# Optimization experiments

Hardware: AMD Instinct MI355X
Metric: run time of the kernel (lower is better)

The kernel has to match this reference:

```python
"""Hybrid parallel-branch decoder block (1 layer).

Residual stream x: (BATCH, SEQ, D_MODEL) float32; positions: (BATCH, SEQ) int32.
Layer:  h = RMSNorm(x)
        z = h @ W_in  -> [pool channels | q | k | v | gate_pool | gate_attn]
        a = multi-scale causal pooling mixer (4 groups, windows 2/4/8/16, pool - x,
            per-group linear map, per-channel scale)            -> D_MODEL wide
        b = sliding-window GQA (window 128, QK-norm, partial rotary, learned sinks)
                                                                -> D_MODEL wide
        x = x + W_out (sigmoid(gate_pool) * a + sigmoid(gate_attn) * b)
        x = x + ConvGLU-FFN(RMSNorm(x))   (up-proj -> causal depthwise conv w=3 -> SiLU gate -> down)
Output: (BATCH, SEQ, D_MODEL).
"""
import jax, jax.numpy as jnp
from jax import lax

D_MODEL = 1024
BATCH = 8
SEQ = 4096
DEPTH = 1

POOL_WINDOWS = (2, 4, 8, 16)
N_POOL_GROUPS = len(POOL_WINDOWS)
POOL_WIDTH = D_MODEL
POOL_GROUP = POOL_WIDTH // N_POOL_GROUPS
HEAD_DIM = 64
N_Q_HEADS = D_MODEL // HEAD_DIM
N_KV_HEADS = 2
GQA_GROUP = N_Q_HEADS // N_KV_HEADS
WINDOW = 128
BLOCK = 128
ROPE_DIM = HEAD_DIM // 4
ROPE_THETA = 500000.0
Q_WIDTH = N_Q_HEADS * HEAD_DIM
KV_WIDTH = N_KV_HEADS * HEAD_DIM
D_FF = 2816
CONV_WIDTH = 3
EPS = 1e-6
IN_WIDTH = POOL_WIDTH + Q_WIDTH + 2 * KV_WIDTH + 2 * D_MODEL


def rmsnorm(x, g):
    xf = x.astype(jnp.float32)
    r = lax.rsqrt(jnp.mean(xf * xf, axis=-1, keepdims=True) + EPS)
    return (xf * r * g.astype(jnp.float32)).astype(x.dtype)


def partial_rope(x, positions):
    half = ROPE_DIM // 2
    inv_freq = ROPE_THETA ** (-jnp.arange(0, ROPE_DIM, 2, dtype=jnp.float32) / ROPE_DIM)
    ang = positions.astype(jnp.float32)[..., None] * inv_freq
    cos = jnp.cos(ang)[:, :, None, :]
    sin = jnp.sin(ang)[:, :, None, :]
    xf = x.astype(jnp.float32)
    x1, x2, xp = xf[..., :half], xf[..., half:ROPE_DIM], xf[..., ROPE_DIM:]
    out = jnp.concatenate([x1 * cos - x2 * sin, x2 * cos + x1 * sin, xp], axis=-1)
    return out.astype(x.dtype)


def pool_mixer(u, w_pool, pool_scale):
    B, S, _ = u.shape
    ug = u.reshape(B, S, N_POOL_GROUPS, POOL_GROUP).astype(jnp.float32)
    cs = jnp.cumsum(ug, axis=1)
    t = jnp.arange(S, dtype=jnp.float32)
    pooled = []
    for g, w in enumerate(POOL_WINDOWS):
        csg = cs[:, :, g]
        shifted = jnp.pad(csg, ((0, 0), (w, 0), (0, 0)))[:, :S]
        count = jnp.minimum(t + 1.0, float(w))[None, :, None]
        pooled.append((csg - shifted) / count)
    pooled = jnp.stack(pooled, axis=2) - ug
    mixed = jnp.einsum('bsgc,gcd->bsgd', pooled.astype(u.dtype), w_pool)
    return mixed.reshape(B, S, POOL_WIDTH) * pool_scale


def swa_sink_attention(q, k, v, sinks):
    B, S = q.shape[0], q.shape[1]
    nb = S // BLOCK
    qb = q.reshape(B, nb, BLOCK, N_KV_HEADS, GQA_GROUP, HEAD_DIM)

    def band(t):
        tb = t.reshape(B, nb, BLOCK, N_KV_HEADS, HEAD_DIM)
        prev = jnp.pad(tb, ((0, 0), (1, 0), (0, 0), (0, 0), (0, 0)))[:, :-1]
        return jnp.concatenate([prev, tb], axis=2)

    kb, vb = band(k), band(v)
    s = jnp.einsum('bnqhgd,bnkhd->bhgnqk', qb, kb,
                   preferred_element_type=jnp.float32)
    q_pos = jnp.arange(BLOCK)[:, None] + BLOCK
    k_pos = jnp.arange(2 * BLOCK)[None, :]
    rel_ok = (k_pos <= q_pos) & (q_pos - k_pos < WINDOW)
    blk_ok = (jnp.arange(nb)[:, None, None] > 0) | (k_pos[None] >= BLOCK)
    mask = rel_ok[None] & blk_ok
    s = jnp.where(mask, s, -jnp.inf)
    sink = sinks.astype(jnp.float32).reshape(1, N_KV_HEADS, GQA_GROUP, 1, 1, 1)
    m = jnp.maximum(jnp.max(s, axis=-1, keepdims=True), sink)
    p = jnp.exp(s - m)
    denom = jnp.sum(p, axis=-1, keepdims=True) + jnp.exp(sink - m)
    probs = (p / denom).astype(v.dtype)
    out = jnp.einsum('bhgnqk,bnkhd->bnqhgd', probs, vb)
    return out.reshape(B, S, Q_WIDTH)


def causal_depthwise_conv(u, w, b):
    S = u.shape[1]
    up = jnp.pad(u, ((0, 0), (CONV_WIDTH - 1, 0), (0, 0)))
    y = b
    for j in range(CONV_WIDTH):
        y = y + w[j] * up[:, j:j + S]
    return y


def setup_inputs(seed: int = 0) -> dict:
    key = jax.random.key(seed)
    ks = jax.random.split(key, 18)
    f32 = jnp.float32
    nrm = lambda k, shape, s: jax.random.normal(k, shape, f32) * s
    x = jax.random.normal(ks[0], (BATCH, SEQ, D_MODEL), f32)
    offsets = jax.random.randint(ks[1], (BATCH, 1), 0, 1024, dtype=jnp.int32)
    positions = offsets + jnp.arange(SEQ, dtype=jnp.int32)[None, :]
    return {
        "x": x,
        "positions": positions,
        "attn_norm": 1.0 + nrm(ks[2], (DEPTH, D_MODEL), 0.05),
        "w_in": nrm(ks[3], (DEPTH, D_MODEL, IN_WIDTH), D_MODEL ** -0.5),
        "b_gate": nrm(ks[4], (DEPTH, 2 * D_MODEL), 0.1),
        "w_pool": nrm(ks[5], (DEPTH, N_POOL_GROUPS, POOL_GROUP, POOL_GROUP), POOL_GROUP ** -0.5),
        "pool_scale": 1.0 + nrm(ks[6], (DEPTH, POOL_WIDTH), 0.1),
        "q_norm": 1.0 + nrm(ks[7], (DEPTH, HEAD_DIM), 0.05),
        "k_norm": 1.0 + nrm(ks[8], (DEPTH, HEAD_DIM), 0.05),
        "sinks": nrm(ks[9], (DEPTH, N_Q_HEADS), 0.5),
        "w_out": nrm(ks[10], (DEPTH, D_MODEL, D_MODEL), D_MODEL ** -0.5),
        "ffn_norm": 1.0 + nrm(ks[11], (DEPTH, D_MODEL), 0.05),
        "w_up": nrm(ks[12], (DEPTH, D_MODEL, 2 * D_FF), D_MODEL ** -0.5),
        "conv_w": nrm(ks[13], (DEPTH, CONV_WIDTH, 2 * D_FF), CONV_WIDTH ** -0.5),
        "conv_b": nrm(ks[14], (DEPTH, 2 * D_FF), 0.02),
        "w_down": nrm(ks[15], (DEPTH, D_FF, D_MODEL), D_FF ** -0.5),
    }


def reference(x, positions, attn_norm, w_in, b_gate, w_pool, pool_scale, q_norm, k_norm,
              sinks, w_out, ffn_norm, w_up, conv_w, conv_b, w_down):
    B, S, _ = x.shape
    scale = HEAD_DIM ** -0.5
    for l in range(DEPTH):
        h = rmsnorm(x, attn_norm[l])
        z = h @ w_in[l]
        o1 = POOL_WIDTH
        o2 = o1 + Q_WIDTH
        o3 = o2 + KV_WIDTH
        o4 = o3 + KV_WIDTH
        u_pool = z[..., :o1]
        q = z[..., o1:o2].reshape(B, S, N_Q_HEADS, HEAD_DIM)
        k = z[..., o2:o3].reshape(B, S, N_KV_HEADS, HEAD_DIM)
        v = z[..., o3:o4].reshape(B, S, N_KV_HEADS, HEAD_DIM)
        gates = jax.nn.sigmoid((z[..., o4:] + b_gate[l]).astype(jnp.float32)).astype(x.dtype)
        g_pool, g_attn = gates[..., :D_MODEL], gates[..., D_MODEL:]

        a = pool_mixer(u_pool, w_pool[l], pool_scale[l])

        q = partial_rope(rmsnorm(q, q_norm[l]), positions) * scale
        k = partial_rope(rmsnorm(k, k_norm[l]), positions)
        b = swa_sink_attention(q, k, v, sinks[l])

        x = x + (g_pool * a + g_attn * b) @ w_out[l]

        h = rmsnorm(x, ffn_norm[l])
        up = causal_depthwise_conv(h @ w_up[l], conv_w[l], conv_b[l])
        gate, val = up[..., :D_FF], up[..., D_FF:]
        x = x + (jax.nn.silu(gate) * val) @ w_down[l]
    return x
```

## Files before the change

kernel.hip:

```cpp
#include <hip/hip_runtime.h>
#include <cstdio>
#include <cstdint>
#include <cmath>

#ifndef MK_N_LAUNCHES
#define MK_N_LAUNCHES 1
#endif

constexpr int DM = 1024, NBATCH = 8, SEQ = 4096, M = NBATCH * SEQ;
constexpr int NIN = 4352, DFF = 2816, NUP = 2 * DFF;
constexpr int ZQ = 1024, ZK = 2048, ZV = 2176, ZG = 2304;
constexpr float EPS = 1e-6f, LOG2E = 1.4426950408889634f;

#define GAS __attribute__((address_space(1)))
#define LAS __attribute__((address_space(3)))
typedef unsigned short bf16_t;
typedef unsigned v4u __attribute__((ext_vector_type(4)));
typedef float f32x4 __attribute__((ext_vector_type(4)));
typedef short bf16x8 __attribute__((ext_vector_type(8)));
typedef GAS unsigned gu32;
#define RLX_AGENT __ATOMIC_RELAXED, __HIP_MEMORY_SCOPE_AGENT
#define LDS_WAIT() asm volatile("s_waitcnt lgkmcnt(0)" ::: "memory")
#define VM_WAIT() asm volatile("s_waitcnt vmcnt(0)" ::: "memory")

__device__ __forceinline__ unsigned f2bf(float f) { unsigned u = __builtin_bit_cast(unsigned, f); return (u + 0x7fffu + ((u >> 16) & 1u)) >> 16; }
typedef float f32x2_t __attribute__((ext_vector_type(2))); typedef __bf16 bf16x2_t __attribute__((ext_vector_type(2)));
__device__ __forceinline__ unsigned pk2(float lo, float hi) { f32x2_t v = {lo, hi}; bf16x2_t b = __builtin_convertvector(v, bf16x2_t); return __builtin_bit_cast(unsigned, b); }
__device__ __forceinline__ float bflo(unsigned w) { return __uint_as_float(w << 16); }
__device__ __forceinline__ float bfhi(unsigned w) { return __uint_as_float(w & 0xffff0000u); }
__device__ __forceinline__ void unpack8(const v4u w, float (&f)[8]) { f[0] = bflo(w.x); f[1] = bfhi(w.x); f[2] = bflo(w.y); f[3] = bfhi(w.y); f[4] = bflo(w.z); f[5] = bfhi(w.z); f[6] = bflo(w.w); f[7] = bfhi(w.w); }
__device__ __forceinline__ v4u pack8(const float (&f)[8]) { v4u w; w.x = pk2(f[0], f[1]); w.y = pk2(f[2], f[3]); w.z = pk2(f[4], f[5]); w.w = pk2(f[6], f[7]); return w; }
__device__ __forceinline__ float sigmoidf_(float x) { return __builtin_amdgcn_rcpf(1.f + __builtin_amdgcn_exp2f(-x * LOG2E)); }

namespace pg8 {
constexpr int BM = 256, BK = 64, HALF = 128, HTB = HALF * BK * 2, STAGE_BYTES = 8 * HTB, NXCD = 8, WGM = 8;
__host__ __device__ __forceinline__ int lds_byte(int r, int c) { const int st = (r >> 4) * 2 + (c >> 5), rr = r & 15, cc = c & 31, ob = rr * 64 + cc * 2; return st * 1024 + (ob ^ (((ob >> 9) & 1) << 5)); }
__host__ __device__ __forceinline__ void stage_rc(int b, int& R, int& C) { const int st = b / 1024, sb = b % 1024, swz = sb ^ (((sb >> 9) & 1) << 5); R = (st >> 1) * 16 + swz / 64; C = (st & 1) * 32 + (swz % 64) / 2; }
__host__ __device__ __forceinline__ int perm32(int rho) { const int n = rho >> 4, i = rho & 15; return 8 * (i >> 2) + 4 * n + (i & 3); }

struct Unit { const char* a; const char* b; int pm, pn; };
struct Gemm { int lda, ldb, K; size_t hstepA, hstepB; };

struct TileOrder {
    int nM, nN, nwg, G, c; const char* A; const char* B; size_t sA, sB, sApn;
    __device__ void init(int nM_, int nN_, int G_, int c_, const void* A_, const void* B_, size_t sA_, size_t sB_, size_t sApn_) { nM = nM_; nN = nN_; nwg = nM * nN; G = G_; c = c_; A = (const char*)A_; B = (const char*)B_; sA = sA_; sB = sB_; sApn = sApn_; }
    __device__ bool next(int i, Unit& u) const {
        const long L = (long)i * G + c; if (L >= nwg) return false;
        int wgid = (int)L; { const int q = nwg / NXCD, r = nwg % NXCD, xcd = wgid % NXCD, off = wgid / NXCD; wgid = (xcd < r ? xcd * (q + 1) : r * (q + 1) + (xcd - r) * q) + off; }
        const int nig = WGM * nN, gid = wgid / nig, fm = gid * WGM, gsz = (nM - fm) < WGM ? (nM - fm) : WGM;
        u.pm = fm + ((wgid % nig) % gsz); u.pn = (wgid % nig) / gsz;
        u.a = A + (size_t)u.pm * sA + (size_t)u.pn * sApn; u.b = B + (size_t)u.pn * sB; return true;
    }
};

template <int BMODE> __device__ __forceinline__ int mapB(int R) { return BMODE == 1 ? ((R & ~31) + perm32(R & 31)) : (BMODE == 2 ? (64 * (R >> 5) + perm32(R & 31)) : R); }
template <int AMODE> __device__ __forceinline__ int mapA(int R) { return AMODE == 1 ? (128 * (R >> 6) + 8 * (R & 15) + ((R >> 4) & 3)) : R; }

template <class Epi, class Sched, bool ALIGN_EPI>
__device__ __forceinline__ void gemm_phase(LAS unsigned char* lds, const Gemm g, const Sched& S, const Epi& E) {
    const int tid = threadIdx.x, wid = __builtin_amdgcn_readfirstlane(tid >> 6), lane = tid & 63, wr = wid >> 2, wc = wid & 3, fr = lane & 15, fq = lane >> 4;
    const int nt = g.K / BK;
    unsigned voffA[2], voffB[2];
#pragma unroll
    for (int i = 0; i < 2; ++i) { int R, C; stage_rc(tid * 16 + i * 8192, R, C); const int Rb = mapB<Epi::BMODE>(R);
        voffA[i] = (unsigned)(mapA<Epi::AMODE>(R) * g.lda + C) * 2u; voffB[i] = (unsigned)(Rb * g.ldb + C) * 2u; }
    const size_t kstep = (size_t)(BK * 2);
    const size_t hstepA = g.hstepA, hstepB = g.hstepB;
    const unsigned ldsw = (unsigned)wid * 1024u;
    const int aoff = lds_byte(wr * 64 + fr, fq * 8), boff = lds_byte(wc * 32 + fr, fq * 8);
#define PG8_SA(b, h) (((b) * 2 + (h)) * HTB)
#define PG8_SB(b, h) ((4 + (b) * 2 + (h)) * HTB)
#define PG8_STAGE(bufoff, gbase, voff) do { _Pragma("unroll") for (int _i = 0; _i < 2; ++_i) \
        __builtin_amdgcn_global_load_lds((const unsigned*)((const char*)(gbase) + (voff)[_i]), (LAS unsigned*)(lds + (bufoff) + ldsw + _i * 8192), 16, 0, 0); } while (0)
#define PG8_LDA(dst, b, h) do { _Pragma("unroll") for (int m = 0; m < 4; ++m) _Pragma("unroll") for (int k = 0; k < 2; ++k) dst[m][k] = *(const LAS bf16x8*)(lds + PG8_SA(b, h) + aoff + m * 2048 + k * 1024); } while (0)
#define PG8_LDB(dst, b, h) do { _Pragma("unroll") for (int n = 0; n < 2; ++n) _Pragma("unroll") for (int k = 0; k < 2; ++k) dst[n][k] = *(const LAS bf16x8*)(lds + PG8_SB(b, h) + boff + n * 2048 + k * 1024); } while (0)
#define PG8_MMA(ai, bj, At, Bt) do { __builtin_amdgcn_s_setprio(1); _Pragma("unroll") for (int m = 0; m < 4; ++m) _Pragma("unroll") for (int n = 0; n < 2; ++n) _Pragma("unroll") for (int k = 0; k < 2; ++k) \
        acc[ai][bj][m][n] = __builtin_amdgcn_mfma_f32_16x16x32_bf16(Bt[n][k], At[m][k], acc[ai][bj][m][n], 0, 0, 0); __builtin_amdgcn_s_setprio(0); } while (0)
#define PG8_WAIT_V(n) asm volatile("s_waitcnt vmcnt(" #n ")" ::: "memory")
#define PG8_WAIT_L(n) asm volatile("s_waitcnt lgkmcnt(" #n ")" ::: "memory")
#define PG8_BAR __builtin_amdgcn_s_barrier()
#define PG8_SCHED __builtin_amdgcn_sched_barrier(0)
    Unit cur, nxt; int ui = 0;
    if (!S.next(0, cur)) return;
    f32x4 acc[2][2][4][2];
#pragma unroll
    for (int a = 0; a < 2; ++a)
#pragma unroll
        for (int b = 0; b < 2; ++b)
#pragma unroll
            for (int m = 0; m < 4; ++m)
#pragma unroll
                for (int n = 0; n < 2; ++n) acc[a][b][m][n] = (f32x4){0.f, 0.f, 0.f, 0.f};
    bf16x8 At[4][2], B0[2][2], B1[2][2];
    const char* cA = cur.a; const char* cB = cur.b;
    PG8_STAGE(PG8_SB(0, 0), cB, voffB); PG8_STAGE(PG8_SB(0, 1), cB + hstepB, voffB); PG8_STAGE(PG8_SA(0, 0), cA, voffA); PG8_STAGE(PG8_SA(0, 1), cA + hstepA, voffA);
    if (wr == 1) PG8_BAR;
    PG8_WAIT_V(2); PG8_BAR;
    PG8_STAGE(PG8_SB(1, 0), cB + kstep, voffB); PG8_STAGE(PG8_SA(1, 0), cA + kstep, voffA); PG8_STAGE(PG8_SB(1, 1), cB + hstepB + kstep, voffB);
    PG8_WAIT_V(6); PG8_BAR;
    for (;;) {
        const bool has_next = S.next(ui + 1, nxt);
        const char* nA = has_next ? nxt.a : cA; const char* nB = has_next ? nxt.b : cB;
        for (int t = 0; t < nt; t += 2) {
            const bool last = (t == nt - 2);
            const char* a1 = cA + (size_t)(t + 1) * kstep;
            const char* a2 = last ? nA : cA + (size_t)(t + 2) * kstep; const char* b2 = last ? nB : cB + (size_t)(t + 2) * kstep;
            const char* a3 = a2 + kstep; const char* b3 = b2 + kstep;
            PG8_LDB(B0, 0, 0); PG8_LDB(B1, 0, 1); PG8_SCHED; PG8_LDA(At, 0, 0); PG8_STAGE(PG8_SA(1, 1), a1 + hstepA, voffA);
            PG8_WAIT_V(8); PG8_WAIT_L(0); PG8_BAR; PG8_MMA(0, 0, At, B0); PG8_MMA(0, 1, At, B1); PG8_BAR; PG8_SCHED;
            PG8_LDA(At, 0, 1); PG8_STAGE(PG8_SB(0, 0), b2, voffB); PG8_STAGE(PG8_SB(0, 1), b2 + hstepB, voffB); PG8_STAGE(PG8_SA(0, 0), a2, voffA);
            PG8_WAIT_V(8); PG8_WAIT_L(0); PG8_BAR; PG8_MMA(1, 0, At, B0); PG8_MMA(1, 1, At, B1); PG8_BAR; PG8_SCHED;
            PG8_LDB(B0, 1, 0); PG8_LDB(B1, 1, 1); PG8_SCHED; PG8_LDA(At, 1, 0); PG8_STAGE(PG8_SA(0, 1), a2 + hstepA, voffA);
            PG8_WAIT_V(8); PG8_WAIT_L(0); PG8_BAR; PG8_MMA(0, 0, At, B0); PG8_MMA(0, 1, At, B1); PG8_BAR; PG8_SCHED;
            PG8_LDA(At, 1, 1); PG8_STAGE(PG8_SB(1, 0), b3, voffB); PG8_STAGE(PG8_SB(1, 1), b3 + hstepB, voffB); PG8_STAGE(PG8_SA(1, 0), a3, voffA);
            PG8_WAIT_V(8); PG8_WAIT_L(0); PG8_BAR; PG8_MMA(1, 0, At, B0); PG8_MMA(1, 1, At, B1); PG8_BAR; PG8_SCHED;
        }
        if constexpr (ALIGN_EPI) { if (wr == 0) PG8_BAR; }
        E(acc, cur, wr, wc, fr, fq);
        if (!has_next) break;
#pragma unroll
        for (int a = 0; a < 2; ++a)
#pragma unroll
            for (int b = 0; b < 2; ++b)
#pragma unroll
                for (int m = 0; m < 4; ++m)
#pragma unroll
                    for (int n = 0; n < 2; ++n) acc[a][b][m][n] = (f32x4){0.f, 0.f, 0.f, 0.f};
        cur = nxt; cA = nA; cB = nB; ++ui;
        if constexpr (ALIGN_EPI) { if (wr == 1) PG8_BAR; }
    }
    PG8_WAIT_V(0);
    if constexpr (!ALIGN_EPI) { if (wr == 0) PG8_BAR; }
    PG8_BAR;
#undef PG8_SA
#undef PG8_SB
#undef PG8_STAGE
#undef PG8_LDA
#undef PG8_LDB
#undef PG8_MMA
#undef PG8_WAIT_V
#undef PG8_WAIT_L
#undef PG8_BAR
#undef PG8_SCHED
}

struct EpiIn {
    static constexpr int BMODE = 2, AMODE = 0;
    const float* r1; const float* qn; const float* kn; const float* bg; bf16_t* U; bf16_t* Q; bf16_t* Kb; bf16_t* Vb; bf16_t* G;
    __device__ __forceinline__ void operator()(const f32x4 (&acc)[2][2][4][2], const Unit& u, int wr, int wc, int fr, int fq) const {
        const int row0 = u.pm * BM + wr * 64 + fr, hc = wc * 64 + 8 * fq, pn = u.pn;
        int mode, ld, coloff; bf16_t* base; const float* par = nullptr; float qs = 1.f;
        if (pn < 4) { mode = 0; base = U; ld = DM; coloff = pn * 256 + hc; }
        else if (pn < 8) { mode = 1; base = Q; ld = DM; coloff = (pn - 4) * 256 + hc; par = qn + 8 * fq; qs = 0.125f * LOG2E; }
        else if (pn == 8) { if (wc < 2) { mode = 1; base = Kb; ld = 128; coloff = hc; par = kn + 8 * fq; } else { mode = 0; base = Vb; ld = 128; coloff = hc - 128; } }
        else { mode = 2; base = G; ld = 2 * DM; coloff = (pn - 9) * 256 + hc; par = bg + coloff; }
        float rs[8];
#pragma unroll
        for (int e = 0; e < 8; ++e) rs[e] = r1[row0 + (e >> 2) * HALF + (e & 3) * 16];
        f32x4 pv[2][2];
#pragma unroll
        for (int bj = 0; bj < 2; ++bj)
#pragma unroll
            for (int n = 0; n < 2; ++n) pv[bj][n] = par ? *(const f32x4*)(par + 32 * bj + 4 * n) : (f32x4){0.f, 0.f, 0.f, 0.f};
        asm volatile("" : "+v"(rs[0]), "+v"(rs[1]), "+v"(rs[2]), "+v"(rs[3]), "+v"(rs[4]), "+v"(rs[5]), "+v"(rs[6]), "+v"(rs[7]));
        asm volatile("" : "+v"(pv[0][0]), "+v"(pv[0][1]), "+v"(pv[1][0]), "+v"(pv[1][1]));
#pragma unroll
        for (int e = 0; e < 8; ++e) { const int ai = e >> 2, m = e & 3; const int row = row0 + ai * HALF + m * 16;
            f32x4 v[2][2];
#pragma unroll
            for (int bj = 0; bj < 2; ++bj)
#pragma unroll
                for (int n = 0; n < 2; ++n) v[bj][n] = acc[ai][bj][m][n] * rs[e];
            if (mode == 1) { float ss = 0.f;
#pragma unroll
                for (int bj = 0; bj < 2; ++bj)
#pragma unroll
                    for (int n = 0; n < 2; ++n) ss += (v[bj][n][0] * v[bj][n][0] + v[bj][n][1] * v[bj][n][1]) + (v[bj][n][2] * v[bj][n][2] + v[bj][n][3] * v[bj][n][3]);
                ss += __shfl_xor(ss, 16); ss += __shfl_xor(ss, 32);
                const float rr = qs / sqrtf(ss * (1.f / 64.f) + EPS);
#pragma unroll
                for (int bj = 0; bj < 2; ++bj)
#pragma unroll
                    for (int n = 0; n < 2; ++n) v[bj][n] = v[bj][n] * rr * pv[bj][n]; }
            else if (mode == 2) {
#pragma unroll
                for (int bj = 0; bj < 2; ++bj)
#pragma unroll
                    for (int n = 0; n < 2; ++n)
#pragma unroll
                        for (int j = 0; j < 4; ++j) v[bj][n][j] = sigmoidf_(v[bj][n][j] + pv[bj][n][j]); }
            bf16_t* rowp = base + (size_t)row * ld + coloff;
#pragma unroll
            for (int bj = 0; bj < 2; ++bj) { v4u w; w.x = pk2(v[bj][0][0], v[bj][0][1]); w.y = pk2(v[bj][0][2], v[bj][0][3]); w.z = pk2(v[bj][1][0], v[bj][1][1]); w.w = pk2(v[bj][1][2], v[bj][1][3]);
                *(v4u*)(rowp + 32 * bj) = w; } }
    }
};
struct EpiRes {
    static constexpr int BMODE = 0, AMODE = 0;
    const float* base; float* out; int ldc;
    __device__ __forceinline__ void operator()(const f32x4 (&acc)[2][2][4][2], const Unit& u, int wr, int wc, int fr, int fq) const {
        const int row0 = u.pm * BM + wr * 64 + fr, col0 = u.pn * BM + wc * 32 + 4 * fq;
#pragma unroll
        for (int ai = 0; ai < 2; ++ai) { f32x4 b[4][2][2];
#pragma unroll
            for (int m = 0; m < 4; ++m)
#pragma unroll
                for (int bj = 0; bj < 2; ++bj)
#pragma unroll
                    for (int n = 0; n < 2; ++n) b[m][bj][n] = *(const f32x4*)(base + (size_t)(row0 + ai * HALF + m * 16) * ldc + col0 + bj * HALF + n * 16);
#pragma unroll
            for (int m = 0; m < 4; ++m) asm volatile("" : "+v"(b[m][0][0]), "+v"(b[m][0][1]), "+v"(b[m][1][0]), "+v"(b[m][1][1]));
#pragma unroll
            for (int m = 0; m < 4; ++m)
#pragma unroll
                for (int bj = 0; bj < 2; ++bj)
#pragma unroll
                    for (int n = 0; n < 2; ++n) *(f32x4*)(out + (size_t)(row0 + ai * HALF + m * 16) * ldc + col0 + bj * HALF + n * 16) = b[m][bj][n] + acc[ai][bj][m][n];
            asm volatile("" ::: "memory"); }
    }
};
struct EpiMix {
    static constexpr int BMODE = 1, AMODE = 0;
    const bf16_t* G; const bf16_t* BO; bf16_t* MIX;
    __device__ __forceinline__ void operator()(const f32x4 (&acc)[2][2][4][2], const Unit& u, int wr, int wc, int fr, int fq) const {
        const int row0 = u.pm * BM + wr * 64 + fr, col0 = u.pn * BM + wc * 32 + 8 * fq;
#pragma unroll
        for (int ai = 0; ai < 2; ++ai)
#pragma unroll
            for (int mh = 0; mh < 2; ++mh) { v4u gp[2][2], ga[2][2], bo[2][2];
#pragma unroll
                for (int mm = 0; mm < 2; ++mm)
#pragma unroll
                    for (int bj = 0; bj < 2; ++bj) { const size_t row = (size_t)(row0 + ai * HALF + (2 * mh + mm) * 16); const int c = col0 + bj * HALF;
                        gp[mm][bj] = *(const v4u*)(G + row * (2 * DM) + c); ga[mm][bj] = *(const v4u*)(G + row * (2 * DM) + DM + c); bo[mm][bj] = *(const v4u*)(BO + row * DM + c); }
                asm volatile("" : "+v"(gp[0][0]), "+v"(gp[0][1]), "+v"(gp[1][0]), "+v"(gp[1][1]), "+v"(ga[0][0]), "+v"(ga[0][1]), "+v"(ga[1][0]), "+v"(ga[1][1]));
                asm volatile("" : "+v"(bo[0][0]), "+v"(bo[0][1]), "+v"(bo[1][0]), "+v"(bo[1][1]));
#pragma unroll
                for (int mm = 0; mm < 2; ++mm)
#pragma unroll
                    for (int bj = 0; bj < 2; ++bj) { const int m = 2 * mh + mm; const size_t row = (size_t)(row0 + ai * HALF + m * 16); const int c = col0 + bj * HALF;
                        float p[8], a[8], b[8], o[8]; unpack8(gp[mm][bj], p); unpack8(ga[mm][bj], a); unpack8(bo[mm][bj], b);
                        const f32x4 a0 = acc[ai][bj][m][0], a1 = acc[ai][bj][m][1];
#pragma unroll
                        for (int j = 0; j < 4; ++j) { o[j] = p[j] * a0[j] + a[j] * b[j]; o[4 + j] = p[4 + j] * a1[j] + a[4 + j] * b[4 + j]; }
                        *(v4u*)(MIX + row * DM + c) = pack8(o); }
                asm volatile("" ::: "memory"); }
    }
};
struct EpiOut1 {
    static constexpr int BMODE = 1, AMODE = 0;
    const float* x; float* out; bf16_t* X1B; float* SSQ;
    __device__ __forceinline__ void operator()(const f32x4 (&acc)[2][2][4][2], const Unit& u, int wr, int wc, int fr, int fq) const {
        const int row0 = u.pm * BM + wr * 64 + fr, col0 = u.pn * BM + wc * 32 + 8 * fq;
#pragma unroll
        for (int ai = 0; ai < 2; ++ai) { f32x4 xv[4][2][2];
#pragma unroll
            for (int m = 0; m < 4; ++m)
#pragma unroll
                for (int bj = 0; bj < 2; ++bj) { const size_t off = (size_t)(row0 + ai * HALF + m * 16) * DM + col0 + bj * HALF; xv[m][bj][0] = *(const f32x4*)(x + off); xv[m][bj][1] = *(const f32x4*)(x + off + 4); }
#pragma unroll
            for (int m = 0; m < 4; ++m) asm volatile("" : "+v"(xv[m][0][0]), "+v"(xv[m][0][1]), "+v"(xv[m][1][0]), "+v"(xv[m][1][1]));
#pragma unroll
            for (int m = 0; m < 4; ++m) { const size_t row = (size_t)(row0 + ai * HALF + m * 16); float ss = 0.f;
#pragma unroll
                for (int bj = 0; bj < 2; ++bj) { const size_t off = row * DM + col0 + bj * HALF;
                    const f32x4 v0 = xv[m][bj][0] + acc[ai][bj][m][0], v1 = xv[m][bj][1] + acc[ai][bj][m][1];
                    *(f32x4*)(out + off) = v0; *(f32x4*)(out + off + 4) = v1;
                    ss += (v0[0] * v0[0] + v0[1] * v0[1]) + (v0[2] * v0[2] + v0[3] * v0[3]) + (v1[0] * v1[0] + v1[1] * v1[1]) + (v1[2] * v1[2] + v1[3] * v1[3]);
                    v4u w; w.x = pk2(v0[0], v0[1]); w.y = pk2(v0[2], v0[3]); w.z = pk2(v1[0], v1[1]); w.w = pk2(v1[2], v1[3]);
                    *(v4u*)(X1B + off) = w; }
                ss += __shfl_xor(ss, 16); ss += __shfl_xor(ss, 32);
                if (fq == 0) SSQ[row * 16 + u.pn * 4 + wc] = ss; }
            asm volatile("" ::: "memory"); }
    }
};
__device__ __forceinline__ float dpp_shr1(float v) { return __int_as_float(__builtin_amdgcn_update_dpp(0, __float_as_int(v), 0x111, 0xf, 0xf, true)); }
__device__ __forceinline__ f32x4 dpp_shr1(f32x4 v) { f32x4 r; r[0] = dpp_shr1(v[0]); r[1] = dpp_shr1(v[1]); r[2] = dpp_shr1(v[2]); r[3] = dpp_shr1(v[3]); return r; }
struct EpiConv {
    static constexpr int BMODE = 1, AMODE = 1;
    const float* ssq; const float* cw; const float* cb; bf16_t* HACT; float* Y01; float* HALO;
    __device__ __forceinline__ void operator()(f32x4 (&acc)[2][2][4][2], const Unit& u, int wr, int wc, int fr, int fq) const {
#define AE(e, bj, n) acc[(e) >> 2][bj][(e) & 3][n]
        const int trow0 = u.pm * BM + 128 * wr + 8 * fr, q = u.pm * 2 + wr, colg = u.pn * 128 + wc * 32 + 8 * fq;
        f32x4 sp[8], cwv[4][4];
#pragma unroll
        for (int e = 0; e < 8; ++e) sp[e] = *(const f32x4*)(ssq + (size_t)(trow0 + e) * 16 + 4 * fq);
#define LDCW(it) do { const int c = ((it) >> 1) * DFF + colg + 4 * ((it) & 1); cwv[it][0] = *(const f32x4*)(cw + c); cwv[it][1] = *(const f32x4*)(cw + NUP + c); cwv[it][2] = *(const f32x4*)(cw + 2 * NUP + c); cwv[it][3] = *(const f32x4*)(cb + c); } while (0)
        LDCW(0);
        asm volatile("" : "+v"(sp[0]), "+v"(sp[1]), "+v"(sp[2]), "+v"(sp[3]), "+v"(sp[4]), "+v"(sp[5]), "+v"(sp[6]), "+v"(sp[7]));
#pragma unroll
        for (int e = 0; e < 8; ++e) { float t = (sp[e].x + sp[e].y) + (sp[e].z + sp[e].w); t += __shfl_xor(t, 16); t += __shfl_xor(t, 32);
            const float r2 = 1.f / sqrtf(t * (1.f / 1024.f) + EPS);
#pragma unroll
            for (int bj = 0; bj < 2; ++bj) { AE(e, bj, 0) *= r2; AE(e, bj, 1) *= r2; }
            asm volatile("" : "+v"(AE(e, 0, 0)), "+v"(AE(e, 0, 1)), "+v"(AE(e, 1, 0)), "+v"(AE(e, 1, 1))); }
        if (fr == 15) {
#pragma unroll
            for (int e = 6; e < 8; ++e)
#pragma unroll
                for (int bj = 0; bj < 2; ++bj) { float* hp = HALO + ((size_t)(q * 2 + (e - 6)) * NUP + bj * DFF + colg); *(f32x4*)hp = AE(e, bj, 0); *(f32x4*)(hp + 4) = AE(e, bj, 1); } }
#pragma unroll
        for (int it = 0; it < 4; ++it) { const int bj = it >> 1, n = it & 1;
            asm volatile("" ::: "memory");
            if (it < 3) LDCW(it + 1);
            asm volatile("" : "+v"(cwv[it][0]), "+v"(cwv[it][1]), "+v"(cwv[it][2]), "+v"(cwv[it][3]));
            const f32x4 w0 = cwv[it][0], w1 = cwv[it][1], w2 = cwv[it][2], bb = cwv[it][3];
            const f32x4 p6 = dpp_shr1(AE(6, bj, n)), p7 = dpp_shr1(AE(7, bj, n));
#pragma unroll
            for (int e = 7; e >= 2; --e) AE(e, bj, n) = w2 * AE(e, bj, n) + (w1 * AE(e - 1, bj, n) + (w0 * AE(e - 2, bj, n) + bb));
            AE(1, bj, n) = w2 * AE(1, bj, n) + (w1 * AE(0, bj, n) + (w0 * p7 + bb));
            AE(0, bj, n) = w2 * AE(0, bj, n) + (w1 * p7 + (w0 * p6 + bb));
            asm volatile("" : "+v"(AE(0, bj, n)), "+v"(AE(1, bj, n)), "+v"(AE(2, bj, n)), "+v"(AE(3, bj, n)), "+v"(AE(4, bj, n)), "+v"(AE(5, bj, n)), "+v"(AE(6, bj, n)), "+v"(AE(7, bj, n))); }
#undef LDCW
        if (fr == 0) {
#pragma unroll
            for (int e = 0; e < 2; ++e)
#pragma unroll
                for (int bj = 0; bj < 2; ++bj) { float* yp = Y01 + ((size_t)(q * 2 + e) * NUP + bj * DFF + colg); *(f32x4*)yp = AE(e, bj, 0); *(f32x4*)(yp + 4) = AE(e, bj, 1); } }
#pragma unroll
        for (int e = 0; e < 8; ++e) { const f32x4 g0 = AE(e, 0, 0), g1 = AE(e, 0, 1), v0 = AE(e, 1, 0), v1 = AE(e, 1, 1); float o[8];
#pragma unroll
            for (int j = 0; j < 4; ++j) { o[j] = g0[j] * sigmoidf_(g0[j]) * v0[j]; o[4 + j] = g1[j] * sigmoidf_(g1[j]) * v1[j]; }
            *(v4u*)(HACT + (size_t)(trow0 + e) * DFF + colg) = pack8(o); asm volatile("" ::: "memory"); }
#undef AE
    }
};
}

constexpr int NWAVES = 8, NTHR = NWAVES * 64;
constexpr int N_PHASES = 13;
constexpr size_t MiB = 1u << 20;
constexpr size_t WS_CTL = 0, CTL_ZERO_BYTES = 1 * MiB;
constexpr size_t WS_R1 = 1 * MiB;
constexpr size_t WS_SSQ = 498 * MiB;
constexpr size_t WS_TAB = 2 * MiB;
constexpr size_t WS_WIN = 4 * MiB, WS_WP = 13 * MiB, WS_WO = 14 * MiB, WS_WU = 16 * MiB, WS_WD = 28 * MiB;
constexpr size_t WS_XB = 34 * MiB;
constexpr size_t WS_Z = 98 * MiB;
constexpr size_t WS_Y01 = WS_Z, WS_HALO = WS_Z + 16 * MiB, WS_HACT = WS_Z + 176 * MiB;
constexpr size_t WS_B = 370 * MiB;
constexpr size_t WS_AP = 434 * MiB;
constexpr size_t WS_END = 500 * MiB;
static_assert(WS_WIN + (size_t)NIN * DM * 2 <= WS_WP && WS_WU + (size_t)NUP * DM * 2 <= WS_WD && WS_WD + (size_t)DM * DFF * 2 <= WS_XB, "weights map");
static_assert(WS_Z + (size_t)M * NIN * 2 <= WS_B && WS_HACT + (size_t)M * DFF * 2 <= WS_SSQ && WS_AP + (size_t)M * DM * 2 <= WS_SSQ, "activation map");
constexpr int CW_BAR = 4096;
constexpr int RING_BYTES = 131072, LDSCTL_OFF = RING_BYTES, MISC_OFF = LDSCTL_OFF + 320, LDS_BYTES = 147456;

#define XB_TMO      128
#define XB_XCNT(j)  (256  + 64 * (j))
#define XB_XSUB(j)  (1280 + 64 * (j))
#define XB_XGEN(j)  (2304 + 64 * (j))
#define XB_TOP      3328
#define XB_TOPGEN   3392
#define XCD_BAR_WORDS 3456
#define XB_SPIN_CAP (1u << 18)
__device__ __forceinline__ unsigned xb_ld(unsigned* p)              { return __hip_atomic_load(p, __ATOMIC_RELAXED, __HIP_MEMORY_SCOPE_AGENT); }
__device__ __forceinline__ unsigned xb_add(unsigned* p, unsigned v) { return __hip_atomic_fetch_add(p, v, __ATOMIC_RELAXED, __HIP_MEMORY_SCOPE_AGENT); }
__device__ __forceinline__ unsigned xb_xcc_id() { return (unsigned)__builtin_amdgcn_s_getreg((3 << 11) | 20) & 0xFu; }
#define XB_SPIN(cond, bar) do { unsigned _sp = 0; while (cond) { __builtin_amdgcn_s_sleep(1); \
    if ((++_sp & 255u) == 0u) { if (xb_ld(&(bar)[XB_TMO])) break; if (_sp > XB_SPIN_CAP) { atomicAdd(&(bar)[XB_TMO], 1u); break; } } } } while (0)
struct XcdBarrier { unsigned* bar; unsigned x; volatile LAS unsigned* st; };
__device__ __forceinline__ XcdBarrier xcd_barrier_post(unsigned* bar, volatile LAS unsigned* st) {
    XcdBarrier b; b.bar = bar; b.x = xb_xcc_id(); b.st = st;
    if (threadIdx.x == 0) (void)xb_add(&bar[XB_XCNT(b.x)], 1u);
    return b;
}
__device__ __forceinline__ void xcd_barrier_complete(unsigned* bar, unsigned x, unsigned& nloc, unsigned& nx) {
    const unsigned G = gridDim.x * gridDim.y * gridDim.z;
    unsigned sum, cnt, mine, sp = 0u;
    for (;;) {
        sum = 0u; cnt = 0u; mine = 0u;
#pragma unroll
        for (unsigned j = 0; j < 16; ++j) { const unsigned c = xb_ld(&bar[XB_XCNT(j)]); sum += c; cnt += (c > 0u) ? 1u : 0u; mine = (j == x) ? c : mine; }
        if (sum == G) break;
        __builtin_amdgcn_s_sleep(1);
        if ((++sp & 255u) == 0u) { if (xb_ld(&bar[XB_TMO])) break; if (sp > XB_SPIN_CAP) { atomicAdd(&bar[XB_TMO], 1u); break; } }
    }
    nloc = mine > 0u ? mine : 1u; nx = cnt > 0u ? cnt : 1u;
}
__device__ __forceinline__ void xcd_barrier(const XcdBarrier& b) {
    asm volatile("s_waitcnt vmcnt(0)" ::: "memory");
    __syncthreads();
    if (threadIdx.x == 0) {
        unsigned* bar = b.bar;
        __builtin_amdgcn_s_waitcnt(0);
        unsigned nloc = b.st[0], nx = b.st[1];
        if (nloc == 0u) { xcd_barrier_complete(bar, b.x, nloc, nx); b.st[0] = nloc; b.st[1] = nx; }
        const unsigned old = xb_add(&bar[XB_XSUB(b.x)], 1u);
        const unsigned gen = old / nloc;
        if (old + 1u == (gen + 1u) * nloc) {
            __builtin_amdgcn_fence(__ATOMIC_RELEASE, "agent");
            asm volatile("s_waitcnt vmcnt(0)" ::: "memory");
            const unsigned og = xb_add(&bar[XB_TOP], 1u);
            const unsigned tg = og / nx;
            if (og + 1u == (tg + 1u) * nx) xb_add(&bar[XB_TOPGEN], 1u);
            else XB_SPIN(xb_ld(&bar[XB_TOPGEN]) == tg, bar);
            __builtin_amdgcn_fence(__ATOMIC_ACQUIRE, "agent");
            xb_add(&bar[XB_XGEN(b.x)], 1u);
            asm volatile("s_waitcnt vmcnt(0)" ::: "memory");
        } else {
            XB_SPIN(xb_ld(&bar[XB_XGEN(b.x)]) == gen, bar);
            __builtin_amdgcn_fence(__ATOMIC_ACQUIRE, "agent");
            asm volatile("s_waitcnt vmcnt(0)" ::: "memory");
        }
    }
    __syncthreads();
}

struct Frame {
    LAS unsigned char* lds; volatile LAS unsigned* MISC; gu32* ctl;
    int tid, lane, wave, vcu, G;
};
__device__ __forceinline__ float wave_sum(float v) {
#pragma unroll
    for (int o = 1; o < 64; o <<= 1) v += __shfl_xor(v, o);
    return v;
}

__device__ __forceinline__ void p0_transpose_item(const float* W, int K, int N, bf16_t* WT, const float* kscale, const float* nscale, LAS float* scr, int item, int lane) {
    const int nblk = N / 32, kb = item / nblk, nb = item % nblk, k0 = 64 * kb, n0 = 32 * nb;
    const float ns = nscale ? nscale[n0 + (lane & 31)] : 1.f;
    float wv[32];
#pragma unroll
    for (int i = 0; i < 32; ++i) wv[i] = W[(size_t)(k0 + 2 * i + (lane >> 5)) * N + n0 + (lane & 31)];
#pragma unroll
    for (int i = 0; i < 32; i += 8) asm volatile("" : "+v"(wv[i]), "+v"(wv[i + 1]), "+v"(wv[i + 2]), "+v"(wv[i + 3]), "+v"(wv[i + 4]), "+v"(wv[i + 5]), "+v"(wv[i + 6]), "+v"(wv[i + 7]));
#pragma unroll
    for (int i = 0; i < 32; ++i) { const int kk = 2 * i + (lane >> 5); const float ks = kscale ? kscale[k0 + kk] : 1.f; scr[kk * 33 + (lane & 31)] = wv[i] * ks * ns; }
    LDS_WAIT(); asm volatile("" ::: "memory");
    const int c = lane & 7;
#pragma unroll
    for (int j = 0; j < 4; ++j) { const int n = (lane >> 3) + 8 * j; const LAS float* s = scr + (8 * c) * 33 + n;
        v4u o; o.x = pk2(s[0 * 33], s[1 * 33]); o.y = pk2(s[2 * 33], s[3 * 33]); o.z = pk2(s[4 * 33], s[5 * 33]); o.w = pk2(s[6 * 33], s[7 * 33]);
        *(GAS v4u*)(WT + (size_t)(n0 + n) * K + k0 + 8 * c) = o; }
    LDS_WAIT(); asm volatile("" ::: "memory");
}
__device__ __forceinline__ void row_bf16_rs(int lane, const float* xrow, bf16_t* orow, float* rs) {
    const GAS f32x4* xr = (const GAS f32x4*)xrow + lane;
    f32x4 v[4]; float s = 0.f;
#pragma unroll
    for (int j = 0; j < 4; ++j) { v[j] = xr[64 * j]; s += (v[j].x * v[j].x + v[j].y * v[j].y) + (v[j].z * v[j].z + v[j].w * v[j].w); }
    s = wave_sum(s);
    if (lane == 0) *rs = 1.f / sqrtf(s * (1.f / DM) + EPS);
    GAS unsigned long long* o8 = (GAS unsigned long long*)orow + lane;
#pragma unroll
    for (int j = 0; j < 4; ++j) o8[64 * j] = (unsigned long long)pk2(v[j].x, v[j].y) | ((unsigned long long)pk2(v[j].z, v[j].w) << 32);
}

typedef float f32x16 __attribute__((ext_vector_type(16)));
typedef short s16x4 __attribute__((ext_vector_type(4)));
constexpr int AT_KP = 72, AT_VP = 260;
constexpr int AT_K_OFF = 0, AT_V_OFF = 256 * AT_KP * 2, AT_W_OFF = 71680, AT_W_BYTES = 4608;
static_assert(AT_V_OFF + 64 * AT_VP * 2 <= AT_W_OFF && AT_W_OFF + 8 * AT_W_BYTES <= RING_BYTES, "attention LDS map");
__device__ __forceinline__ int crow16(int r, int hi) { return (r & 3) + 8 * (r >> 2) + 4 * hi; }
__device__ __forceinline__ void attn_phase(Frame& F, const bf16_t* Q, int ldq, const bf16_t* K, int ldk, const bf16_t* V, int ldv, const float* TAB, const float* sinks, bf16_t* BO) {
    LAS bf16_t* Ks = (LAS bf16_t*)(F.lds + AT_K_OFF); LAS bf16_t* Vt = (LAS bf16_t*)(F.lds + AT_V_OFF);
    LAS bf16_t* stg = (LAS bf16_t*)(F.lds + AT_W_OFF + F.wave * AT_W_BYTES); LAS float* wsf = (LAS float*)(F.lds + AT_W_OFF + F.wave * AT_W_BYTES + 4096);
    const int lane = F.lane, r32 = lane & 31, hi = lane >> 5;
    const float NEG = -INFINITY;
    for (int unit = F.vcu; unit < NBATCH * 32 * 2; unit += F.G) {
        const int kvh = unit & 1, nblk = (unit >> 1) & 31, b = unit >> 6;
        const long row0 = (long)b * SEQ + (long)nblk * 128;
        __syncthreads();
#pragma unroll
        for (int i = 0; i < 4; ++i) { const int c = F.tid + i * NTHR, r = c >> 3, ch = c & 7; const long grow = row0 - 128 + r; v4u kv = {0u, 0u, 0u, 0u}, vv = {0u, 0u, 0u, 0u};
            const bool live = grow >= (long)b * SEQ;
            if (live) { kv = *(const v4u*)(K + (size_t)grow * ldk + 64 * kvh + 8 * ch); vv = *(const v4u*)(V + (size_t)grow * ldv + 64 * kvh + 8 * ch); }
            {
                v4u pr; pr.x = __shfl_xor(kv.x, 1); pr.y = __shfl_xor(kv.y, 1); pr.z = __shfl_xor(kv.z, 1); pr.w = __shfl_xor(kv.w, 1);
                if (live && ch < 2) { float a[8], p[8], o[8]; unpack8(kv, a); unpack8(pr, p);
                    const float* tb = TAB + (size_t)grow * 16; const f32x4 c0 = *(const f32x4*)tb, c1 = *(const f32x4*)(tb + 4), s0 = *(const f32x4*)(tb + 8), s1 = *(const f32x4*)(tb + 12);
                    const float sg = ch == 0 ? -1.f : 1.f;
#pragma unroll
                    for (int j = 0; j < 4; ++j) { o[j] = a[j] * c0[j] + sg * p[j] * s0[j]; o[4 + j] = a[4 + j] * c1[j] + sg * p[4 + j] * s1[j]; }
                    kv = pack8(o); } }
            *(LAS v4u*)(Ks + r * AT_KP + 8 * ch) = kv;
            LAS bf16_t* vp = Vt + (8 * ch) * AT_VP + r;
            vp[0 * AT_VP] = (bf16_t)(vv.x & 0xffffu); vp[1 * AT_VP] = (bf16_t)(vv.x >> 16); vp[2 * AT_VP] = (bf16_t)(vv.y & 0xffffu); vp[3 * AT_VP] = (bf16_t)(vv.y >> 16);
            vp[4 * AT_VP] = (bf16_t)(vv.z & 0xffffu); vp[5 * AT_VP] = (bf16_t)(vv.z >> 16); vp[6 * AT_VP] = (bf16_t)(vv.w & 0xffffu); vp[7 * AT_VP] = (bf16_t)(vv.w >> 16); }
        __syncthreads();
        const int head = kvh * 8 + F.wave;
        const float sinkv = sinks[head] * LOG2E;
#pragma unroll 1
        for (int c = 0; c < 4; ++c) {
            const bf16_t* qp = Q + (size_t)(row0 + 32 * c + r32) * ldq + 64 * head + 8 * hi;
            bf16x8 qf[4];
#pragma unroll
            for (int s = 0; s < 4; ++s) qf[s] = *(const bf16x8*)(qp + 16 * s);
            {
                const float* tb = TAB + (size_t)(row0 + 32 * c + r32) * 16; const f32x4 c0 = *(const f32x4*)tb, c1 = *(const f32x4*)(tb + 4), s0 = *(const f32x4*)(tb + 8), s1 = *(const f32x4*)(tb + 12);
                const v4u w = __builtin_bit_cast(v4u, qf[0]); v4u pr; pr.x = __shfl_xor(w.x, 32); pr.y = __shfl_xor(w.y, 32); pr.z = __shfl_xor(w.z, 32); pr.w = __shfl_xor(w.w, 32);
                float a[8], p[8], o[8]; unpack8(w, a); unpack8(pr, p); const float sg = hi == 0 ? -1.f : 1.f;
#pragma unroll
                for (int j = 0; j < 4; ++j) { o[j] = a[j] * c0[j] + sg * p[j] * s0[j]; o[4 + j] = a[4 + j] * c1[j] + sg * p[4 + j] * s1[j]; }
                qf[0] = __builtin_bit_cast(bf16x8, pack8(o)); }
            f32x16 S[5];
#pragma unroll
            for (int t = 0; t < 5; ++t) {
#pragma unroll
                for (int r = 0; r < 16; ++r) S[t][r] = 0.f;
                const LAS bf16_t* kp = Ks + ((c + t) * 32 + r32) * AT_KP + 8 * hi;
#pragma unroll
                for (int s = 0; s < 4; ++s) { const bf16x8 kf = *(const LAS bf16x8*)(kp + 16 * s); S[t] = __builtin_amdgcn_mfma_f32_32x32x16_bf16(kf, qf[s], S[t], 0, 0, 0); }
            }
#pragma unroll
            for (int r = 0; r < 16; ++r) { const int jj = crow16(r, hi); if (!(jj > r32)) S[0][r] = NEG; if (!(jj <= r32)) S[4][r] = NEG; }
#pragma unroll
            for (int t = 0; t < 5; ++t) { if (nblk == 0 && c + t < 4) {
#pragma unroll
                for (int r = 0; r < 16; ++r) S[t][r] = NEG; } }
            float mx = NEG;
#pragma unroll
            for (int t = 0; t < 5; ++t)
#pragma unroll
                for (int r = 0; r < 16; ++r) mx = fmaxf(mx, S[t][r]);
            mx = fmaxf(mx, __shfl_xor(mx, 32)); mx = fmaxf(mx, sinkv);
            float l = 0.f;
#pragma unroll
            for (int t = 0; t < 5; ++t)
#pragma unroll
                for (int r = 0; r < 16; ++r) { const float p = __builtin_amdgcn_exp2f(S[t][r] - mx); S[t][r] = p; l += p; }
            l += __shfl_xor(l, 32); l += __builtin_amdgcn_exp2f(sinkv - mx);
            f32x16 O[2];
#pragma unroll
            for (int r = 0; r < 16; ++r) { O[0][r] = 0.f; O[1][r] = 0.f; }
#pragma unroll
            for (int t = 0; t < 5; ++t)
#pragma unroll
                for (int s = 0; s < 2; ++s) {
                    v4u pw; pw.x = pk2(S[t][8 * s + 0], S[t][8 * s + 1]); pw.y = pk2(S[t][8 * s + 2], S[t][8 * s + 3]); pw.z = pk2(S[t][8 * s + 4], S[t][8 * s + 5]); pw.w = pk2(S[t][8 * s + 6], S[t][8 * s + 7]);
                    const bf16x8 xs = __builtin_bit_cast(bf16x8, pw);
#pragma unroll
                    for (int d0 = 0; d0 < 2; ++d0) { const LAS bf16_t* vp = Vt + (32 * d0 + r32) * AT_VP + (c + t) * 32 + 16 * s + 4 * hi;
                        const s16x4 lo = *(const LAS s16x4*)vp, hh = *(const LAS s16x4*)(vp + 8);
                        const bf16x8 vf = __builtin_shufflevector(lo, hh, 0, 1, 2, 3, 4, 5, 6, 7);
                        O[d0] = __builtin_amdgcn_mfma_f32_32x32x16_bf16(xs, vf, O[d0], 0, 0, 0); }
                }
            asm volatile("s_waitcnt lgkmcnt(0)" ::: "memory");
            if (hi == 0) wsf[r32] = 1.f / l;
            asm volatile("s_waitcnt lgkmcnt(0)" ::: "memory");
#pragma unroll
            for (int r = 0; r < 16; ++r) { const int qi = crow16(r, hi); const float inv = wsf[qi];
                stg[qi * 64 + r32] = (bf16_t)f2bf(O[0][r] * inv); stg[qi * 64 + 32 + r32] = (bf16_t)f2bf(O[1][r] * inv); }
            asm volatile("s_waitcnt lgkmcnt(0)" ::: "memory");
#pragma unroll
            for (int i = 0; i < 4; ++i) { const int row = i * 8 + (lane >> 3), ch = lane & 7; const v4u v = *(const LAS v4u*)(stg + row * 64 + ch * 8);
                *(v4u*)(BO + (size_t)(row0 + 32 * c + row) * DM + 64 * head + 8 * ch) = v; }
            asm volatile("s_waitcnt lgkmcnt(0)" ::: "memory");
        }
    }
    __syncthreads();
}

template <int G_> __device__ __forceinline__ void pool_prep_item(const bf16_t* U, bf16_t* P, int tb, int ch) {
    constexpr int W = 2 << G_, NR = 8 + W - 1;
    const int t0 = tb * 8, ts0 = t0 & (SEQ - 1);
    v4u rows[NR];
#pragma unroll
    for (int k = 0; k < NR; ++k) { const int tseq = ts0 - (W - 1) + k; rows[k] = (v4u){0u, 0u, 0u, 0u}; if (tseq >= 0) rows[k] = *(const v4u*)(U + (size_t)(t0 - (W - 1) + k) * DM + 8 * ch); }
    float s[8];
#pragma unroll
    for (int j = 0; j < 8; ++j) s[j] = 0.f;
#pragma unroll
    for (int k = 0; k < W; ++k) { float f[8]; unpack8(rows[k], f);
#pragma unroll
        for (int j = 0; j < 8; ++j) s[j] += f[j]; }
#pragma unroll
    for (int t = 0; t < 8; ++t) { float u[8]; unpack8(rows[t + W - 1], u);
        if (t > 0) { float o[8]; unpack8(rows[t - 1], o);
#pragma unroll
            for (int j = 0; j < 8; ++j) s[j] += u[j] - o[j]; }
        const int cnt = (ts0 + t + 1 < W) ? ts0 + t + 1 : W; const float ic = 1.f / (float)cnt; float r[8];
#pragma unroll
        for (int j = 0; j < 8; ++j) r[j] = s[j] * ic - u[j];
        *(v4u*)(P + (size_t)(t0 + t) * DM + 8 * ch) = pack8(r); }
}

__device__ __forceinline__ void rows4_bf16_rs(int lane, const float* xrow, bf16_t* orow, float* rs) {
    f32x4 v[4][4];
#pragma unroll
    for (int r = 0; r < 4; ++r)
#pragma unroll
        for (int j = 0; j < 4; ++j) v[r][j] = *((const GAS f32x4*)(xrow + (size_t)r * DM) + lane + 64 * j);
#pragma unroll
    for (int r = 0; r < 4; ++r) asm volatile("" : "+v"(v[r][0]), "+v"(v[r][1]), "+v"(v[r][2]), "+v"(v[r][3]));
#pragma unroll
    for (int r = 0; r < 4; ++r) { float s = 0.f;
#pragma unroll
        for (int j = 0; j < 4; ++j) s += (v[r][j].x * v[r][j].x + v[r][j].y * v[r][j].y) + (v[r][j].z * v[r][j].z + v[r][j].w * v[r][j].w);
        s = wave_sum(s);
        if (lane == 0) rs[r] = 1.f / sqrtf(s * (1.f / DM) + EPS);
        GAS unsigned long long* o8 = (GAS unsigned long long*)(orow + (size_t)r * DM) + lane;
#pragma unroll
        for (int j = 0; j < 4; ++j) o8[64 * j] = (unsigned long long)pk2(v[r][j].x, v[r][j].y) | ((unsigned long long)pk2(v[r][j].z, v[r][j].w) << 32); }
}

struct Args { const void* in[16]; float* out; unsigned char* ws; double invf[8]; int ph_lo, ph_hi, li, pad; };

__global__ void __launch_bounds__(NTHR, 2) mega_fwd(Args args) {
    extern __shared__ __attribute__((aligned(16))) unsigned char lds[];
    Frame F;
    F.lds = (LAS unsigned char*)lds;
    F.MISC = (volatile LAS unsigned*)(F.lds + MISC_OFF);
    F.tid = threadIdx.x; F.lane = F.tid & 63; F.wave = __builtin_amdgcn_readfirstlane(F.tid >> 6);
    F.G = gridDim.x; { const int bx = blockIdx.x; F.vcu = (F.G % 8 == 0) ? (bx % 8) * (F.G / 8) + bx / 8 : bx; }
    unsigned char* ws = args.ws;
    F.ctl = (gu32*)(ws + WS_CTL);
    const float* x = (const float*)args.in[0]; const int* positions = (const int*)args.in[1]; const float* attn_norm = (const float*)args.in[2];
    const float* w_in = (const float*)args.in[3]; const float* b_gate = (const float*)args.in[4]; const float* w_pool = (const float*)args.in[5];
    const float* pool_scale = (const float*)args.in[6]; const float* q_norm = (const float*)args.in[7]; const float* k_norm = (const float*)args.in[8];
    const float* sinks = (const float*)args.in[9]; const float* w_out = (const float*)args.in[10]; const float* ffn_norm = (const float*)args.in[11];
    const float* w_up = (const float*)args.in[12]; const float* conv_w = (const float*)args.in[13]; const float* conv_b = (const float*)args.in[14];
    const float* w_down = (const float*)args.in[15];
    float* out = args.out;
    float* R1 = (float*)(ws + WS_R1); float* SSQ = (float*)(ws + WS_SSQ); float* TAB = (float*)(ws + WS_TAB);
    bf16_t* Win_t = (bf16_t*)(ws + WS_WIN); bf16_t* Wp_t = (bf16_t*)(ws + WS_WP); bf16_t* Wo_t = (bf16_t*)(ws + WS_WO); bf16_t* Wu_t = (bf16_t*)(ws + WS_WU); bf16_t* Wd_t = (bf16_t*)(ws + WS_WD);
    bf16_t* XB = (bf16_t*)(ws + WS_XB); bf16_t* U = (bf16_t*)(ws + WS_Z); bf16_t* QB = (bf16_t*)(ws + WS_Z + 64 * MiB); bf16_t* KB = (bf16_t*)(ws + WS_Z + 128 * MiB); bf16_t* VB = (bf16_t*)(ws + WS_Z + 136 * MiB); bf16_t* GB = (bf16_t*)(ws + WS_Z + 144 * MiB); float* Y01 = (float*)(ws + WS_Y01); float* HALO = (float*)(ws + WS_HALO); bf16_t* HACT = (bf16_t*)(ws + WS_HACT);
    bf16_t* BO = (bf16_t*)(ws + WS_B); bf16_t* AP = (bf16_t*)(ws + WS_AP);

    for (int u = F.tid; u < (LDS_BYTES - LDSCTL_OFF) / 4; u += NTHR) ((LAS unsigned*)(F.lds + LDSCTL_OFF))[u] = 0u;
    __syncthreads();
    XcdBarrier bar; bar.bar = (unsigned*)(F.ctl + CW_BAR) + args.li * XCD_BAR_WORDS; bar.x = 0; bar.st = nullptr;
    if (MK_N_LAUNCHES == 1) bar = xcd_barrier_post((unsigned*)(F.ctl + CW_BAR) + args.li * XCD_BAR_WORDS, F.MISC + 8);
#define GRID_BAR() do { if (MK_N_LAUNCHES == 1) xcd_barrier(bar); } while (0)
    const int lo = args.ph_lo, hi = args.ph_hi;
#define IN(k) (lo <= (k) && (k) < hi)
#define BOTH(k) (IN(k) && IN((k) + 1))
    const int gt = F.vcu * NTHR + F.tid, GT = F.G * NTHR;
    const int gw = F.vcu * NWAVES + F.wave, NGW = F.G * NWAVES;

    if (IN(0)) {
        LAS float* scr = (LAS float*)(F.lds + F.wave * 16384);
        constexpr int I_IN = (DM / 64) * (NIN / 32), I_P = (256 / 64) * (256 / 32), I_O = (DM / 64) * (DM / 32), I_U = (DM / 64) * (NUP / 32), I_D = (DFF / 64) * (DM / 32);
        constexpr int NITEMS = I_IN + 4 * I_P + I_O + I_U + I_D;
        for (int it = gw; it < NITEMS; it += NGW) {
            int r = it;
            if (r < I_IN) { p0_transpose_item(w_in, DM, NIN, Win_t, attn_norm, nullptr, scr, r, F.lane); continue; } r -= I_IN;
            if (r < 4 * I_P) { const int g = r / I_P; p0_transpose_item(w_pool + (size_t)g * 65536, 256, 256, Wp_t + (size_t)g * 65536, nullptr, pool_scale + 256 * g, scr, r % I_P, F.lane); continue; } r -= 4 * I_P;
            if (r < I_O) { p0_transpose_item(w_out, DM, DM, Wo_t, nullptr, nullptr, scr, r, F.lane); continue; } r -= I_O;
            if (r < I_U) { p0_transpose_item(w_up, DM, NUP, Wu_t, ffn_norm, nullptr, scr, r, F.lane); continue; } r -= I_U;
            p0_transpose_item(w_down, DFF, DM, Wd_t, nullptr, nullptr, scr, r, F.lane);
        }
        for (int m = 4 * gw; m < M; m += 4 * NGW) rows4_bf16_rs(F.lane, x + (size_t)m * DM, XB + (size_t)m * DM, R1 + m);
        for (int idx = gt; idx < M * 8; idx += GT) { const int m = idx >> 3, j = idx & 7;
            double rev = (double)positions[m] * args.invf[j]; rev -= floor(rev); const float fr = (float)rev;
            TAB[(size_t)m * 16 + j] = __builtin_amdgcn_cosf(fr); TAB[(size_t)m * 16 + 8 + j] = __builtin_amdgcn_sinf(fr); }
        if (BOTH(0)) GRID_BAR();
    }
    if (IN(1)) {
        pg8::Gemm g{DM, DM, DM, (size_t)128 * DM * 2, (size_t)32 * DM * 2};
        pg8::TileOrder S; S.init(M / 256, NIN / 256, F.G, (int)blockIdx.x, XB, Win_t, (size_t)256 * DM * 2, (size_t)256 * DM * 2, 0);
        pg8::EpiIn E{R1, q_norm, k_norm, b_gate, U, QB, KB, VB, GB};
        pg8::gemm_phase<pg8::EpiIn, pg8::TileOrder, true>(F.lds, g, S, E);
        if (BOTH(1)) GRID_BAR();
    }
    if (IN(2)) {
        bf16_t* P = XB;
        for (int wi = gw; wi < 8192; wi += NGW) { const int g = wi >> 11, tb = 2 * (wi & 2047) + (F.lane >> 5), ch = 32 * g + (F.lane & 31);
            if (g == 0) pool_prep_item<0>(U, P, tb, ch); else if (g == 1) pool_prep_item<1>(U, P, tb, ch); else if (g == 2) pool_prep_item<2>(U, P, tb, ch); else pool_prep_item<3>(U, P, tb, ch); }
        attn_phase(F, QB, DM, KB, 128, VB, 128, TAB, sinks, BO);
        if (BOTH(2)) GRID_BAR();
    }
    if (IN(4)) {
        pg8::Gemm g{DM, 256, 256, (size_t)128 * DM * 2, (size_t)128 * 256 * 2};
        pg8::TileOrder S; S.init(M / 256, 4, F.G, (int)blockIdx.x, XB, Wp_t, (size_t)256 * DM * 2, (size_t)256 * 256 * 2, (size_t)256 * 2);
        pg8::EpiMix E{GB, BO, AP};
        pg8::gemm_phase<pg8::EpiMix, pg8::TileOrder, true>(F.lds, g, S, E);
        if (BOTH(4)) GRID_BAR();
    }
    if (IN(6)) {
        pg8::Gemm g{DM, DM, DM, (size_t)128 * DM * 2, (size_t)128 * DM * 2};
        pg8::TileOrder S; S.init(M / 256, DM / 256, F.G, (int)blockIdx.x, AP, Wo_t, (size_t)256 * DM * 2, (size_t)256 * DM * 2, 0);
        pg8::EpiOut1 E{x, out, XB, SSQ};
        pg8::gemm_phase<pg8::EpiOut1, pg8::TileOrder, true>(F.lds, g, S, E);
        if (BOTH(6)) GRID_BAR();
    }
    if (IN(8)) {
        pg8::Gemm g{DM, DM, DM, (size_t)4 * DM * 2, (size_t)DFF * DM * 2};
        pg8::TileOrder S; S.init(M / 256, DFF / 128, F.G, (int)blockIdx.x, XB, Wu_t, (size_t)256 * DM * 2, (size_t)128 * DM * 2, 0);
        pg8::EpiConv E{SSQ, conv_w, conv_b, HACT, Y01, HALO};
        pg8::gemm_phase<pg8::EpiConv, pg8::TileOrder, true>(F.lds, g, S, E);
        if (BOTH(8)) GRID_BAR();
    }
    if (IN(12)) {
        pg8::Gemm g{DFF, DFF, DFF, (size_t)128 * DFF * 2, (size_t)128 * DFF * 2};
        pg8::TileOrder S; S.init(M / 256, DM / 256, F.G, (int)blockIdx.x, HACT, Wd_t, (size_t)256 * DFF * 2, (size_t)256 * DFF * 2, 0);
        { pg8::Unit fu;
          for (int ui = 0; S.next(ui, fu); ++ui)
            for (int idx = F.tid; idx < 2 * (DFF / 8); idx += NTHR) { const int q = fu.pm * 2 + idx / (DFF / 8), c8 = idx % (DFF / 8);
                if ((q & 31) == 0) continue;
                float y0[16], y1[16];
#pragma unroll
                for (int h = 0; h < 2; ++h)
#pragma unroll
                    for (int v = 0; v < 2; ++v) { const int c = h * DFF + 8 * c8 + 4 * v;
                        const f32x4 a0 = *(const f32x4*)(Y01 + (size_t)(q * 2 + 0) * NUP + c), a1 = *(const f32x4*)(Y01 + (size_t)(q * 2 + 1) * NUP + c);
                        const f32x4 h6 = *(const f32x4*)(HALO + (size_t)((q - 1) * 2 + 0) * NUP + c), h7 = *(const f32x4*)(HALO + (size_t)((q - 1) * 2 + 1) * NUP + c);
                        const f32x4 w0 = *(const f32x4*)(conv_w + c), w1 = *(const f32x4*)(conv_w + NUP + c);
                        const f32x4 r0 = a0 + w1 * h7 + w0 * h6, r1 = a1 + w0 * h7;
#pragma unroll
                        for (int j = 0; j < 4; ++j) { y0[8 * h + 4 * v + j] = r0[j]; y1[8 * h + 4 * v + j] = r1[j]; } }
                float o0[8], o1[8];
#pragma unroll
                for (int j = 0; j < 8; ++j) { o0[j] = y0[j] * sigmoidf_(y0[j]) * y0[8 + j]; o1[j] = y1[j] * sigmoidf_(y1[j]) * y1[8 + j]; }
                *(v4u*)(HACT + (size_t)(q * 128 + 0) * DFF + 8 * c8) = pack8(o0); *(v4u*)(HACT + (size_t)(q * 128 + 1) * DFF + 8 * c8) = pack8(o1); }
          VM_WAIT(); __syncthreads(); }
        pg8::EpiRes E{out, out, DM};
        pg8::gemm_phase<pg8::EpiRes, pg8::TileOrder, true>(F.lds, g, S, E);
    }
#undef IN
#undef BOTH
}

extern "C" void kernel_launch(void* const* d_in, const int* in_sizes, int n_in, void* d_out, int out_size, void* d_ws, size_t ws_size, hipStream_t stream) {
    static int grid = 0;
    if (grid == 0) {
        if (n_in != 16 || in_sizes[0] != M * DM || out_size != M * DM || ws_size < WS_END) { fprintf(stderr, "kernel_launch: unexpected shapes (n_in %d, in0 %d, out %d, ws %zu); nothing launched\n", n_in, n_in > 0 ? in_sizes[0] : -1, out_size, ws_size); grid = -1; return; }
        int dev = 0, cus = 0, per_cu = 0;
        if (hipGetDevice(&dev) != hipSuccess || hipDeviceGetAttribute(&cus, hipDeviceAttributeMultiprocessorCount, dev) != hipSuccess) { grid = -1; return; }
        if (hipFuncSetAttribute((const void*)mega_fwd, hipFuncAttributeMaxDynamicSharedMemorySize, LDS_BYTES) != hipSuccess) { fprintf(stderr, "kernel_launch: hipFuncSetAttribute failed\n"); grid = -1; return; }
        if (hipOccupancyMaxActiveBlocksPerMultiprocessor(&per_cu, (const void*)mega_fwd, NTHR, LDS_BYTES) != hipSuccess || per_cu < 1) { fprintf(stderr, "kernel_launch: occupancy query reports %d blocks per CU\n", per_cu); (void)hipGetLastError(); grid = -1; return; }
        grid = cus;
    }
    if (grid < 0) return;
    if (hipMemsetAsync((char*)d_ws + WS_CTL, 0, CTL_ZERO_BYTES, stream) != hipSuccess) return;
    Args a{};
    for (int i = 0; i < 16; ++i) a.in[i] = d_in[i];
    a.out = (float*)d_out; a.ws = (unsigned char*)d_ws;
    for (int j = 0; j < 8; ++j) a.invf[j] = std::pow(500000.0, -(double)j / 8.0) / 6.283185307179586476925;
#ifdef PROBE_HI
    a.ph_lo = 0; a.ph_hi = PROBE_HI; a.li = 1; hipLaunchKernelGGL(mega_fwd, dim3(grid), dim3(NTHR), LDS_BYTES, stream, a);
#endif
    if (MK_N_LAUNCHES == 1) { a.ph_lo = 0; a.ph_hi = N_PHASES; a.li = 0; hipLaunchKernelGGL(mega_fwd, dim3(grid), dim3(NTHR), LDS_BYTES, stream, a); }
    else for (int p = 0; p < N_PHASES; ++p) { a.ph_lo = p; a.ph_hi = p + 1; a.li = p; hipLaunchKernelGGL(mega_fwd, dim3(grid), dim3(NTHR), LDS_BYTES, stream, a); }
}
```

Measured before the change: 1.127 ms.

## Move K rope into GEMM epilogue, prefetch attention KV, defer gate sigmoid, drop fp32 residual store

K rope now runs once in the input-projection epilogue, so the attention phase no longer re-ropes K for every unit. Attention prefetches the next unit's K/V into registers and double-buffers Q loads per chunk. The gate sigmoid moves from the input epilogue into the mix epilogue. The intermediate fp32 residual store is dropped, and the final GEMM adds the bf16 residual copy instead of reloading fp32. Other additions: rsqrt intrinsics and probe flags that can skip epilogues or attention. Risks are precision loss from the bf16 residual and extra register pressure from prefetching.

```diff
diff --git a/kernel.hip b/kernel.hip
--- a/kernel.hip
+++ b/kernel.hip
@@ -146,13 +146,14 @@
 
 struct EpiIn {
     static constexpr int BMODE = 2, AMODE = 0;
-    const float* r1; const float* qn; const float* kn; const float* bg; bf16_t* U; bf16_t* Q; bf16_t* Kb; bf16_t* Vb; bf16_t* G;
+    const float* r1; const float* qn; const float* kn; const float* bg; bf16_t* U; bf16_t* Q; bf16_t* Kb; bf16_t* Vb; bf16_t* G; const float* TAB; int fl;
     __device__ __forceinline__ void operator()(const f32x4 (&acc)[2][2][4][2], const Unit& u, int wr, int wc, int fr, int fq) const {
+        if (fl & 2) return;
         const int row0 = u.pm * BM + wr * 64 + fr, hc = wc * 64 + 8 * fq, pn = u.pn;
-        int mode, ld, coloff; bf16_t* base; const float* par = nullptr; float qs = 1.f;
+        int mode, ld, coloff; bf16_t* base; const float* par = nullptr; float qs = 1.f; bool rope = false;
         if (pn < 4) { mode = 0; base = U; ld = DM; coloff = pn * 256 + hc; }
         else if (pn < 8) { mode = 1; base = Q; ld = DM; coloff = (pn - 4) * 256 + hc; par = qn + 8 * fq; qs = 0.125f * LOG2E; }
-        else if (pn == 8) { if (wc < 2) { mode = 1; base = Kb; ld = 128; coloff = hc; par = kn + 8 * fq; } else { mode = 0; base = Vb; ld = 128; coloff = hc - 128; } }
+        else if (pn == 8) { if (wc < 2) { mode = 1; base = Kb; ld = 128; coloff = hc; par = kn + 8 * fq; rope = true; } else { mode = 0; base = Vb; ld = 128; coloff = hc - 128; } }
         else { mode = 2; base = G; ld = 2 * DM; coloff = (pn - 9) * 256 + hc; par = bg + coloff; }
         float rs[8];
 #pragma unroll
@@ -177,22 +178,28 @@
 #pragma unroll
                     for (int n = 0; n < 2; ++n) ss += (v[bj][n][0] * v[bj][n][0] + v[bj][n][1] * v[bj][n][1]) + (v[bj][n][2] * v[bj][n][2] + v[bj][n][3] * v[bj][n][3]);
                 ss += __shfl_xor(ss, 16); ss += __shfl_xor(ss, 32);
-                const float rr = qs / sqrtf(ss * (1.f / 64.f) + EPS);
+                const float rr = qs * __builtin_amdgcn_rsqf(ss * (1.f / 64.f) + EPS);
 #pragma unroll
                 for (int bj = 0; bj < 2; ++bj)
 #pragma unroll
-                    for (int n = 0; n < 2; ++n) v[bj][n] = v[bj][n] * rr * pv[bj][n]; }
+                    for (int n = 0; n < 2; ++n) v[bj][n] = v[bj][n] * rr * pv[bj][n];
+                if (rope) {
+                    f32x4 p0, p1;
+#pragma unroll
+                    for (int j = 0; j < 4; ++j) { p0[j] = __shfl_xor(v[0][0][j], 16); p1[j] = __shfl_xor(v[0][1][j], 16); }
+                    if (fq < 2) { const float* tb = TAB + (size_t)row * 16; const f32x4 c0 = *(const f32x4*)tb, c1 = *(const f32x4*)(tb + 4), s0 = *(const f32x4*)(tb + 8), s1 = *(const f32x4*)(tb + 12);
+                        const float sg = fq == 0 ? -1.f : 1.f; v[0][0] = v[0][0] * c0 + sg * (p0 * s0); v[0][1] = v[0][1] * c1 + sg * (p1 * s1); } } }
             else if (mode == 2) {
 #pragma unroll
                 for (int bj = 0; bj < 2; ++bj)
 #pragma unroll
                     for (int n = 0; n < 2; ++n)
 #pragma unroll
-                        for (int j = 0; j < 4; ++j) v[bj][n][j] = sigmoidf_(v[bj][n][j] + pv[bj][n][j]); }
+                        for (int j = 0; j < 4; ++j) v[bj][n][j] = v[bj][n][j] + pv[bj][n][j]; }
             bf16_t* rowp = base + (size_t)row * ld + coloff;
 #pragma unroll
             for (int bj = 0; bj < 2; ++bj) { v4u w; w.x = pk2(v[bj][0][0], v[bj][0][1]); w.y = pk2(v[bj][0][2], v[bj][0][3]); w.z = pk2(v[bj][1][0], v[bj][1][1]); w.w = pk2(v[bj][1][2], v[bj][1][3]);
-                *(v4u*)(rowp + 32 * bj) = w; } }
+                if (!(fl & 1)) *(v4u*)(rowp + 32 * bj) = w; else asm volatile("" :: "v"(w)); } }
     }
 };
 struct EpiRes {
@@ -219,6 +226,27 @@
             asm volatile("" ::: "memory"); }
     }
 };
+struct EpiOut2 {
+    static constexpr int BMODE = 1, AMODE = 0;
+    const bf16_t* base; float* out;
+    __device__ __forceinline__ void operator()(const f32x4 (&acc)[2][2][4][2], const Unit& u, int wr, int wc, int fr, int fq) const {
+        const int row0 = u.pm * BM + wr * 64 + fr, col0 = u.pn * BM + wc * 32 + 8 * fq;
+#pragma unroll
+        for (int ai = 0; ai < 2; ++ai) { v4u b[4][2];
+#pragma unroll
+            for (int m = 0; m < 4; ++m)
+#pragma unroll
+                for (int bj = 0; bj < 2; ++bj) b[m][bj] = *(const v4u*)(base + (size_t)(row0 + ai * HALF + m * 16) * DM + col0 + bj * HALF);
+            asm volatile("" : "+v"(b[0][0]), "+v"(b[0][1]), "+v"(b[1][0]), "+v"(b[1][1]), "+v"(b[2][0]), "+v"(b[2][1]), "+v"(b[3][0]), "+v"(b[3][1]));
+#pragma unroll
+            for (int m = 0; m < 4; ++m)
+#pragma unroll
+                for (int bj = 0; bj < 2; ++bj) { float f[8]; unpack8(b[m][bj], f); float* op = out + (size_t)(row0 + ai * HALF + m * 16) * DM + col0 + bj * HALF;
+                    const f32x4 a0 = acc[ai][bj][m][0], a1 = acc[ai][bj][m][1];
+                    *(f32x4*)op = (f32x4){f[0] + a0[0], f[1] + a0[1], f[2] + a0[2], f[3] + a0[3]}; *(f32x4*)(op + 4) = (f32x4){f[4] + a1[0], f[5] + a1[1], f[6] + a1[2], f[7] + a1[3]}; }
+            asm volatile("" ::: "memory"); }
+    }
+};
 struct EpiMix {
     static constexpr int BMODE = 1, AMODE = 0;
     const bf16_t* G; const bf16_t* BO; bf16_t* MIX;
@@ -242,7 +270,7 @@
                         float p[8], a[8], b[8], o[8]; unpack8(gp[mm][bj], p); unpack8(ga[mm][bj], a); unpack8(bo[mm][bj], b);
                         const f32x4 a0 = acc[ai][bj][m][0], a1 = acc[ai][bj][m][1];
 #pragma unroll
-                        for (int j = 0; j < 4; ++j) { o[j] = p[j] * a0[j] + a[j] * b[j]; o[4 + j] = p[4 + j] * a1[j] + a[4 + j] * b[4 + j]; }
+                        for (int j = 0; j < 4; ++j) { o[j] = sigmoidf_(p[j]) * a0[j] + sigmoidf_(a[j]) * b[j]; o[4 + j] = sigmoidf_(p[4 + j]) * a1[j] + sigmoidf_(a[4 + j]) * b[4 + j]; }
                         *(v4u*)(MIX + row * DM + c) = pack8(o); }
                 asm volatile("" ::: "memory"); }
     }
@@ -265,7 +293,6 @@
 #pragma unroll
                 for (int bj = 0; bj < 2; ++bj) { const size_t off = row * DM + col0 + bj * HALF;
                     const f32x4 v0 = xv[m][bj][0] + acc[ai][bj][m][0], v1 = xv[m][bj][1] + acc[ai][bj][m][1];
-                    *(f32x4*)(out + off) = v0; *(f32x4*)(out + off + 4) = v1;
                     ss += (v0[0] * v0[0] + v0[1] * v0[1]) + (v0[2] * v0[2] + v0[3] * v0[3]) + (v1[0] * v1[0] + v1[1] * v1[1]) + (v1[2] * v1[2] + v1[3] * v1[3]);
                     v4u w; w.x = pk2(v0[0], v0[1]); w.y = pk2(v0[2], v0[3]); w.z = pk2(v1[0], v1[1]); w.w = pk2(v1[2], v1[3]);
                     *(v4u*)(X1B + off) = w; }
@@ -278,8 +305,9 @@
 __device__ __forceinline__ f32x4 dpp_shr1(f32x4 v) { f32x4 r; r[0] = dpp_shr1(v[0]); r[1] = dpp_shr1(v[1]); r[2] = dpp_shr1(v[2]); r[3] = dpp_shr1(v[3]); return r; }
 struct EpiConv {
     static constexpr int BMODE = 1, AMODE = 1;
-    const float* ssq; const float* cw; const float* cb; bf16_t* HACT; float* Y01; float* HALO;
+    const float* ssq; const float* cw; const float* cb; bf16_t* HACT; float* Y01; float* HALO; int fl;
     __device__ __forceinline__ void operator()(f32x4 (&acc)[2][2][4][2], const Unit& u, int wr, int wc, int fr, int fq) const {
+        if (fl & 2) return;
 #define AE(e, bj, n) acc[(e) >> 2][bj][(e) & 3][n]
         const int trow0 = u.pm * BM + 128 * wr + 8 * fr, q = u.pm * 2 + wr, colg = u.pn * 128 + wc * 32 + 8 * fq;
         f32x4 sp[8], cwv[4][4];
@@ -290,7 +318,7 @@
         asm volatile("" : "+v"(sp[0]), "+v"(sp[1]), "+v"(sp[2]), "+v"(sp[3]), "+v"(sp[4]), "+v"(sp[5]), "+v"(sp[6]), "+v"(sp[7]));
 #pragma unroll
         for (int e = 0; e < 8; ++e) { float t = (sp[e].x + sp[e].y) + (sp[e].z + sp[e].w); t += __shfl_xor(t, 16); t += __shfl_xor(t, 32);
-            const float r2 = 1.f / sqrtf(t * (1.f / 1024.f) + EPS);
+            const float r2 = __builtin_amdgcn_rsqf(t * (1.f / 1024.f) + EPS);
 #pragma unroll
             for (int bj = 0; bj < 2; ++bj) { AE(e, bj, 0) *= r2; AE(e, bj, 1) *= r2; }
             asm volatile("" : "+v"(AE(e, 0, 0)), "+v"(AE(e, 0, 1)), "+v"(AE(e, 1, 0)), "+v"(AE(e, 1, 1))); }
@@ -321,7 +349,7 @@
         for (int e = 0; e < 8; ++e) { const f32x4 g0 = AE(e, 0, 0), g1 = AE(e, 0, 1), v0 = AE(e, 1, 0), v1 = AE(e, 1, 1); float o[8];
 #pragma unroll
             for (int j = 0; j < 4; ++j) { o[j] = g0[j] * sigmoidf_(g0[j]) * v0[j]; o[4 + j] = g1[j] * sigmoidf_(g1[j]) * v1[j]; }
-            *(v4u*)(HACT + (size_t)(trow0 + e) * DFF + colg) = pack8(o); asm volatile("" ::: "memory"); }
+            const v4u pw = pack8(o); if (!(fl & 1)) *(v4u*)(HACT + (size_t)(trow0 + e) * DFF + colg) = pw; else asm volatile("" :: "v"(pw)); asm volatile("" ::: "memory"); }
 #undef AE
     }
 };
@@ -441,7 +469,7 @@
 #pragma unroll
     for (int j = 0; j < 4; ++j) { v[j] = xr[64 * j]; s += (v[j].x * v[j].x + v[j].y * v[j].y) + (v[j].z * v[j].z + v[j].w * v[j].w); }
     s = wave_sum(s);
-    if (lane == 0) *rs = 1.f / sqrtf(s * (1.f / DM) + EPS);
+    if (lane == 0) *rs = __builtin_amdgcn_rsqf(s * (1.f / DM) + EPS);
     GAS unsigned long long* o8 = (GAS unsigned long long*)orow + lane;
 #pragma unroll
     for (int j = 0; j < 4; ++j) o8[64 * j] = (unsigned long long)pk2(v[j].x, v[j].y) | ((unsigned long long)pk2(v[j].z, v[j].w) << 32);
@@ -453,102 +481,111 @@
 constexpr int AT_K_OFF = 0, AT_V_OFF = 256 * AT_KP * 2, AT_W_OFF = 71680, AT_W_BYTES = 4608;
 static_assert(AT_V_OFF + 64 * AT_VP * 2 <= AT_W_OFF && AT_W_OFF + 8 * AT_W_BYTES <= RING_BYTES, "attention LDS map");
 __device__ __forceinline__ int crow16(int r, int hi) { return (r & 3) + 8 * (r >> 2) + 4 * hi; }
+__device__ __forceinline__ void attn_chunk(int c, int nblk, int lane, bf16x8 q0, bf16x8 q1, bf16x8 q2, bf16x8 q3, f32x4 t0, f32x4 t1, f32x4 t2, f32x4 t3, float sinkv,
+                                           const LAS bf16_t* Ks, const LAS bf16_t* Vt, LAS bf16_t* stg, LAS float* wsf, bf16_t* orow  ) {
+    const int r32 = lane & 31, hi = lane >> 5; const float NEG = -INFINITY;
+    {
+        const v4u w = __builtin_bit_cast(v4u, q0); v4u pr; pr.x = __shfl_xor(w.x, 32); pr.y = __shfl_xor(w.y, 32); pr.z = __shfl_xor(w.z, 32); pr.w = __shfl_xor(w.w, 32);
+        float a[8], p[8], o[8]; unpack8(w, a); unpack8(pr, p); const float sg = hi == 0 ? -1.f : 1.f;
+#pragma unroll
+        for (int j = 0; j < 4; ++j) { o[j] = a[j] * t0[j] + sg * p[j] * t2[j]; o[4 + j] = a[4 + j] * t1[j] + sg * p[4 + j] * t3[j]; }
+        q0 = __builtin_bit_cast(bf16x8, pack8(o)); }
+    f32x16 S[5];
+#pragma unroll
+    for (int t = 0; t < 5; ++t) {
+#pragma unroll
+        for (int r = 0; r < 16; ++r) S[t][r] = 0.f;
+        const LAS bf16_t* kp = Ks + ((c + t) * 32 + r32) * AT_KP + 8 * hi;
+        S[t] = __builtin_amdgcn_mfma_f32_32x32x16_bf16(*(const LAS bf16x8*)(kp), q0, S[t], 0, 0, 0);
+        S[t] = __builtin_amdgcn_mfma_f32_32x32x16_bf16(*(const LAS bf16x8*)(kp + 16), q1, S[t], 0, 0, 0);
+        S[t] = __builtin_amdgcn_mfma_f32_32x32x16_bf16(*(const LAS bf16x8*)(kp + 32), q2, S[t], 0, 0, 0);
+        S[t] = __builtin_amdgcn_mfma_f32_32x32x16_bf16(*(const LAS bf16x8*)(kp + 48), q3, S[t], 0, 0, 0);
+    }
+#pragma unroll
+    for (int r = 0; r < 16; ++r) { const int jj = crow16(r, hi); if (!(jj > r32)) S[0][r] = NEG; if (!(jj <= r32)) S[4][r] = NEG; }
+#pragma unroll
+    for (int t = 0; t < 5; ++t) { if (nblk == 0 && c + t < 4) {
+#pragma unroll
+        for (int r = 0; r < 16; ++r) S[t][r] = NEG; } }
+    float mx = NEG;
+#pragma unroll
+    for (int t = 0; t < 5; ++t)
+#pragma unroll
+        for (int r = 0; r < 16; ++r) mx = fmaxf(mx, S[t][r]);
+    mx = fmaxf(mx, __shfl_xor(mx, 32)); mx = fmaxf(mx, sinkv);
+    float l = 0.f;
+#pragma unroll
+    for (int t = 0; t < 5; ++t)
+#pragma unroll
+        for (int r = 0; r < 16; ++r) { const float p = __builtin_amdgcn_exp2f(S[t][r] - mx); S[t][r] = p; l += p; }
+    l += __shfl_xor(l, 32); l += __builtin_amdgcn_exp2f(sinkv - mx);
+    f32x16 O[2];
+#pragma unroll
+    for (int r = 0; r < 16; ++r) { O[0][r] = 0.f; O[1][r] = 0.f; }
+#pragma unroll
+    for (int t = 0; t < 5; ++t)
+#pragma unroll
+        for (int s = 0; s < 2; ++s) {
+            v4u pw; pw.x = pk2(S[t][8 * s + 0], S[t][8 * s + 1]); pw.y = pk2(S[t][8 * s + 2], S[t][8 * s + 3]); pw.z = pk2(S[t][8 * s + 4], S[t][8 * s + 5]); pw.w = pk2(S[t][8 * s + 6], S[t][8 * s + 7]);
+            const bf16x8 xs = __builtin_bit_cast(bf16x8, pw);
+#pragma unroll
+            for (int d0 = 0; d0 < 2; ++d0) { const LAS bf16_t* vp = Vt + (32 * d0 + r32) * AT_VP + (c + t) * 32 + 16 * s + 4 * hi;
+                const s16x4 lo = *(const LAS s16x4*)vp, hh = *(const LAS s16x4*)(vp + 8);
+                const bf16x8 vf = __builtin_shufflevector(lo, hh, 0, 1, 2, 3, 4, 5, 6, 7);
+                O[d0] = __builtin_amdgcn_mfma_f32_32x32x16_bf16(xs, vf, O[d0], 0, 0, 0); }
+        }
+    asm volatile("s_waitcnt lgkmcnt(0)" ::: "memory");
+    if (hi == 0) wsf[r32] = 1.f / l;
+    asm volatile("s_waitcnt lgkmcnt(0)" ::: "memory");
+#pragma unroll
+    for (int r = 0; r < 16; ++r) { const int qi = crow16(r, hi); const float inv = wsf[qi];
+        stg[qi * 64 + r32] = (bf16_t)f2bf(O[0][r] * inv); stg[qi * 64 + 32 + r32] = (bf16_t)f2bf(O[1][r] * inv); }
+    asm volatile("s_waitcnt lgkmcnt(0)" ::: "memory");
+#pragma unroll
+    for (int i = 0; i < 4; ++i) { const int row = i * 8 + (lane >> 3), ch = lane & 7; const v4u v = *(const LAS v4u*)(stg + row * 64 + ch * 8);
+        *(v4u*)(orow + (size_t)row * DM + 8 * ch) = v; }
+    asm volatile("s_waitcnt lgkmcnt(0)" ::: "memory");
+}
 __device__ __forceinline__ void attn_phase(Frame& F, const bf16_t* Q, int ldq, const bf16_t* K, int ldk, const bf16_t* V, int ldv, const float* TAB, const float* sinks, bf16_t* BO) {
     LAS bf16_t* Ks = (LAS bf16_t*)(F.lds + AT_K_OFF); LAS bf16_t* Vt = (LAS bf16_t*)(F.lds + AT_V_OFF);
     LAS bf16_t* stg = (LAS bf16_t*)(F.lds + AT_W_OFF + F.wave * AT_W_BYTES); LAS float* wsf = (LAS float*)(F.lds + AT_W_OFF + F.wave * AT_W_BYTES + 4096);
     const int lane = F.lane, r32 = lane & 31, hi = lane >> 5;
-    const float NEG = -INFINITY;
-    for (int unit = F.vcu; unit < NBATCH * 32 * 2; unit += F.G) {
+    constexpr int NU = NBATCH * 32 * 2;
+    v4u kvr[4], vvr[4];
+#define AT_LOAD_KV(un) do { const int kvh_ = (un) & 1, b_ = (un) >> 6; const long row0_ = (long)b_ * SEQ + (long)(((un) >> 1) & 31) * 128; \
+        _Pragma("unroll") for (int i = 0; i < 4; ++i) { const int c_ = F.tid + i * NTHR, r_ = c_ >> 3, ch_ = c_ & 7; const long grow_ = row0_ - 128 + r_; kvr[i] = (v4u){0u, 0u, 0u, 0u}; vvr[i] = (v4u){0u, 0u, 0u, 0u}; \
+            if (grow_ >= (long)b_ * SEQ) { kvr[i] = *(const v4u*)(K + (size_t)grow_ * ldk + 64 * kvh_ + 8 * ch_); vvr[i] = *(const v4u*)(V + (size_t)grow_ * ldv + 64 * kvh_ + 8 * ch_); } } } while (0)
+#define AT_LOAD_Q(c, qq, tt) do { const size_t qrow_ = (size_t)(row0 + 32 * (c) + r32); const bf16_t* qp_ = Q + qrow_ * ldq + 64 * head + 8 * hi; const float* tb_ = TAB + qrow_ * 16; \
+        qq[0] = *(const bf16x8*)qp_; qq[1] = *(const bf16x8*)(qp_ + 16); qq[2] = *(const bf16x8*)(qp_ + 32); qq[3] = *(const bf16x8*)(qp_ + 48); \
+        tt[0] = *(const f32x4*)tb_; tt[1] = *(const f32x4*)(tb_ + 4); tt[2] = *(const f32x4*)(tb_ + 8); tt[3] = *(const f32x4*)(tb_ + 12); } while (0)
+    int unit = F.vcu;
+    if (unit < NU) AT_LOAD_KV(unit);
+    while (unit < NU) {
         const int kvh = unit & 1, nblk = (unit >> 1) & 31, b = unit >> 6;
         const long row0 = (long)b * SEQ + (long)nblk * 128;
+        const int head = kvh * 8 + F.wave;
+        const float sinkv = sinks[head] * LOG2E;
+        bf16x8 qa[4], qb[4]; f32x4 ta[4], tb[4];
+        AT_LOAD_Q(0, qa, ta);
         __syncthreads();
 #pragma unroll
-        for (int i = 0; i < 4; ++i) { const int c = F.tid + i * NTHR, r = c >> 3, ch = c & 7; const long grow = row0 - 128 + r; v4u kv = {0u, 0u, 0u, 0u}, vv = {0u, 0u, 0u, 0u};
-            const bool live = grow >= (long)b * SEQ;
-            if (live) { kv = *(const v4u*)(K + (size_t)grow * ldk + 64 * kvh + 8 * ch); vv = *(const v4u*)(V + (size_t)grow * ldv + 64 * kvh + 8 * ch); }
-            {
-                v4u pr; pr.x = __shfl_xor(kv.x, 1); pr.y = __shfl_xor(kv.y, 1); pr.z = __shfl_xor(kv.z, 1); pr.w = __shfl_xor(kv.w, 1);
-                if (live && ch < 2) { float a[8], p[8], o[8]; unpack8(kv, a); unpack8(pr, p);
-                    const float* tb = TAB + (size_t)grow * 16; const f32x4 c0 = *(const f32x4*)tb, c1 = *(const f32x4*)(tb + 4), s0 = *(const f32x4*)(tb + 8), s1 = *(const f32x4*)(tb + 12);
-                    const float sg = ch == 0 ? -1.f : 1.f;
-#pragma unroll
-                    for (int j = 0; j < 4; ++j) { o[j] = a[j] * c0[j] + sg * p[j] * s0[j]; o[4 + j] = a[4 + j] * c1[j] + sg * p[4 + j] * s1[j]; }
-                    kv = pack8(o); } }
-            *(LAS v4u*)(Ks + r * AT_KP + 8 * ch) = kv;
-            LAS bf16_t* vp = Vt + (8 * ch) * AT_VP + r;
+        for (int i = 0; i < 4; ++i) { const int c = F.tid + i * NTHR, r = c >> 3, ch = c & 7;
+            *(LAS v4u*)(Ks + r * AT_KP + 8 * ch) = kvr[i];
+            LAS bf16_t* vp = Vt + (8 * ch) * AT_VP + r; const v4u vv = vvr[i];
             vp[0 * AT_VP] = (bf16_t)(vv.x & 0xffffu); vp[1 * AT_VP] = (bf16_t)(vv.x >> 16); vp[2 * AT_VP] = (bf16_t)(vv.y & 0xffffu); vp[3 * AT_VP] = (bf16_t)(vv.y >> 16);
             vp[4 * AT_VP] = (bf16_t)(vv.z & 0xffffu); vp[5 * AT_VP] = (bf16_t)(vv.z >> 16); vp[6 * AT_VP] = (bf16_t)(vv.w & 0xffffu); vp[7 * AT_VP] = (bf16_t)(vv.w >> 16); }
         __syncthreads();
-        const int head = kvh * 8 + F.wave;
-        const float sinkv = sinks[head] * LOG2E;
-#pragma unroll 1
-        for (int c = 0; c < 4; ++c) {
-            const bf16_t* qp = Q + (size_t)(row0 + 32 * c + r32) * ldq + 64 * head + 8 * hi;
-            bf16x8 qf[4];
-#pragma unroll
-            for (int s = 0; s < 4; ++s) qf[s] = *(const bf16x8*)(qp + 16 * s);
-            {
-                const float* tb = TAB + (size_t)(row0 + 32 * c + r32) * 16; const f32x4 c0 = *(const f32x4*)tb, c1 = *(const f32x4*)(tb + 4), s0 = *(const f32x4*)(tb + 8), s1 = *(const f32x4*)(tb + 12);
-                const v4u w = __builtin_bit_cast(v4u, qf[0]); v4u pr; pr.x = __shfl_xor(w.x, 32); pr.y = __shfl_xor(w.y, 32); pr.z = __shfl_xor(w.z, 32); pr.w = __shfl_xor(w.w, 32);
-                float a[8], p[8], o[8]; unpack8(w, a); unpack8(pr, p); const float sg = hi == 0 ? -1.f : 1.f;
-#pragma unroll
-                for (int j = 0; j < 4; ++j) { o[j] = a[j] * c0[j] + sg * p[j] * s0[j]; o[4 + j] = a[4 + j] * c1[j] + sg * p[4 + j] * s1[j]; }
-                qf[0] = __builtin_bit_cast(bf16x8, pack8(o)); }
-            f32x16 S[5];
-#pragma unroll
-            for (int t = 0; t < 5; ++t) {
-#pragma unroll
-                for (int r = 0; r < 16; ++r) S[t][r] = 0.f;
-                const LAS bf16_t* kp = Ks + ((c + t) * 32 + r32) * AT_KP + 8 * hi;
-#pragma unroll
-                for (int s = 0; s < 4; ++s) { const bf16x8 kf = *(const LAS bf16x8*)(kp + 16 * s); S[t] = __builtin_amdgcn_mfma_f32_32x32x16_bf16(kf, qf[s], S[t], 0, 0, 0); }
-            }
-#pragma unroll
-            for (int r = 0; r < 16; ++r) { const int jj = crow16(r, hi); if (!(jj > r32)) S[0][r] = NEG; if (!(jj <= r32)) S[4][r] = NEG; }
-#pragma unroll
-            for (int t = 0; t < 5; ++t) { if (nblk == 0 && c + t < 4) {
-#pragma unroll
-                for (int r = 0; r < 16; ++r) S[t][r] = NEG; } }
-            float mx = NEG;
-#pragma unroll
-            for (int t = 0; t < 5; ++t)
-#pragma unroll
-                for (int r = 0; r < 16; ++r) mx = fmaxf(mx, S[t][r]);
-            mx = fmaxf(mx, __shfl_xor(mx, 32)); mx = fmaxf(mx, sinkv);
-            float l = 0.f;
-#pragma unroll
-            for (int t = 0; t < 5; ++t)
-#pragma unroll
-                for (int r = 0; r < 16; ++r) { const float p = __builtin_amdgcn_exp2f(S[t][r] - mx); S[t][r] = p; l += p; }
-            l += __shfl_xor(l, 32); l += __builtin_amdgcn_exp2f(sinkv - mx);
-            f32x16 O[2];
-#pragma unroll
-            for (int r = 0; r < 16; ++r) { O[0][r] = 0.f; O[1][r] = 0.f; }
-#pragma unroll
-            for (int t = 0; t < 5; ++t)
-#pragma unroll
-                for (int s = 0; s < 2; ++s) {
-                    v4u pw; pw.x = pk2(S[t][8 * s + 0], S[t][8 * s + 1]); pw.y = pk2(S[t][8 * s + 2], S[t][8 * s + 3]); pw.z = pk2(S[t][8 * s + 4], S[t][8 * s + 5]); pw.w = pk2(S[t][8 * s + 6], S[t][8 * s + 7]);
-                    const bf16x8 xs = __builtin_bit_cast(bf16x8, pw);
-#pragma unroll
-                    for (int d0 = 0; d0 < 2; ++d0) { const LAS bf16_t* vp = Vt + (32 * d0 + r32) * AT_VP + (c + t) * 32 + 16 * s + 4 * hi;
-                        const s16x4 lo = *(const LAS s16x4*)vp, hh = *(const LAS s16x4*)(vp + 8);
-                        const bf16x8 vf = __builtin_shufflevector(lo, hh, 0, 1, 2, 3, 4, 5, 6, 7);
-                        O[d0] = __builtin_amdgcn_mfma_f32_32x32x16_bf16(xs, vf, O[d0], 0, 0, 0); }
-                }
-            asm volatile("s_waitcnt lgkmcnt(0)" ::: "memory");
-            if (hi == 0) wsf[r32] = 1.f / l;
-            asm volatile("s_waitcnt lgkmcnt(0)" ::: "memory");
-#pragma unroll
-            for (int r = 0; r < 16; ++r) { const int qi = crow16(r, hi); const float inv = wsf[qi];
-                stg[qi * 64 + r32] = (bf16_t)f2bf(O[0][r] * inv); stg[qi * 64 + 32 + r32] = (bf16_t)f2bf(O[1][r] * inv); }
-            asm volatile("s_waitcnt lgkmcnt(0)" ::: "memory");
-#pragma unroll
-            for (int i = 0; i < 4; ++i) { const int row = i * 8 + (lane >> 3), ch = lane & 7; const v4u v = *(const LAS v4u*)(stg + row * 64 + ch * 8);
-                *(v4u*)(BO + (size_t)(row0 + 32 * c + row) * DM + 64 * head + 8 * ch) = v; }
-            asm volatile("s_waitcnt lgkmcnt(0)" ::: "memory");
-        }
-    }
+        const int next = unit + F.G;
+        if (next < NU) AT_LOAD_KV(next);
+        bf16_t* ob = BO + (size_t)row0 * DM + 64 * head;
+        AT_LOAD_Q(1, qb, tb); attn_chunk(0, nblk, lane, qa[0], qa[1], qa[2], qa[3], ta[0], ta[1], ta[2], ta[3], sinkv, Ks, Vt, stg, wsf, ob);
+        AT_LOAD_Q(2, qa, ta); attn_chunk(1, nblk, lane, qb[0], qb[1], qb[2], qb[3], tb[0], tb[1], tb[2], tb[3], sinkv, Ks, Vt, stg, wsf, ob + (size_t)32 * DM);
+        AT_LOAD_Q(3, qb, tb); attn_chunk(2, nblk, lane, qa[0], qa[1], qa[2], qa[3], ta[0], ta[1], ta[2], ta[3], sinkv, Ks, Vt, stg, wsf, ob + (size_t)64 * DM);
+        attn_chunk(3, nblk, lane, qb[0], qb[1], qb[2], qb[3], tb[0], tb[1], tb[2], tb[3], sinkv, Ks, Vt, stg, wsf, ob + (size_t)96 * DM);
+        unit = next;
+    }
+#undef AT_LOAD_KV
+#undef AT_LOAD_Q
     __syncthreads();
 }
 
@@ -589,13 +626,13 @@
 #pragma unroll
         for (int j = 0; j < 4; ++j) s += (v[r][j].x * v[r][j].x + v[r][j].y * v[r][j].y) + (v[r][j].z * v[r][j].z + v[r][j].w * v[r][j].w);
         s = wave_sum(s);
-        if (lane == 0) rs[r] = 1.f / sqrtf(s * (1.f / DM) + EPS);
+        if (lane == 0) rs[r] = __builtin_amdgcn_rsqf(s * (1.f / DM) + EPS);
         GAS unsigned long long* o8 = (GAS unsigned long long*)(orow + (size_t)r * DM) + lane;
 #pragma unroll
         for (int j = 0; j < 4; ++j) o8[64 * j] = (unsigned long long)pk2(v[r][j].x, v[r][j].y) | ((unsigned long long)pk2(v[r][j].z, v[r][j].w) << 32); }
 }
 
-struct Args { const void* in[16]; float* out; unsigned char* ws; double invf[8]; int ph_lo, ph_hi, li, pad; };
+struct Args { const void* in[16]; float* out; unsigned char* ws; double invf[8]; int ph_lo, ph_hi, li, flags; };
 
 __global__ void __launch_bounds__(NTHR, 2) mega_fwd(Args args) {
     extern __shared__ __attribute__((aligned(16))) unsigned char lds[];
@@ -650,7 +687,7 @@
     if (IN(1)) {
         pg8::Gemm g{DM, DM, DM, (size_t)128 * DM * 2, (size_t)32 * DM * 2};
         pg8::TileOrder S; S.init(M / 256, NIN / 256, F.G, (int)blockIdx.x, XB, Win_t, (size_t)256 * DM * 2, (size_t)256 * DM * 2, 0);
-        pg8::EpiIn E{R1, q_norm, k_norm, b_gate, U, QB, KB, VB, GB};
+        pg8::EpiIn E{R1, q_norm, k_norm, b_gate, U, QB, KB, VB, GB, TAB, args.flags};
         pg8::gemm_phase<pg8::EpiIn, pg8::TileOrder, true>(F.lds, g, S, E);
         if (BOTH(1)) GRID_BAR();
     }
@@ -658,7 +695,7 @@
         bf16_t* P = XB;
         for (int wi = gw; wi < 8192; wi += NGW) { const int g = wi >> 11, tb = 2 * (wi & 2047) + (F.lane >> 5), ch = 32 * g + (F.lane & 31);
             if (g == 0) pool_prep_item<0>(U, P, tb, ch); else if (g == 1) pool_prep_item<1>(U, P, tb, ch); else if (g == 2) pool_prep_item<2>(U, P, tb, ch); else pool_prep_item<3>(U, P, tb, ch); }
-        attn_phase(F, QB, DM, KB, 128, VB, 128, TAB, sinks, BO);
+        if (!(args.flags & 4)) attn_phase(F, QB, DM, KB, 128, VB, 128, TAB, sinks, BO);
         if (BOTH(2)) GRID_BAR();
     }
     if (IN(4)) {
@@ -678,7 +715,7 @@
     if (IN(8)) {
         pg8::Gemm g{DM, DM, DM, (size_t)4 * DM * 2, (size_t)DFF * DM * 2};
         pg8::TileOrder S; S.init(M / 256, DFF / 128, F.G, (int)blockIdx.x, XB, Wu_t, (size_t)256 * DM * 2, (size_t)128 * DM * 2, 0);
-        pg8::EpiConv E{SSQ, conv_w, conv_b, HACT, Y01, HALO};
+        pg8::EpiConv E{SSQ, conv_w, conv_b, HACT, Y01, HALO, args.flags};
         pg8::gemm_phase<pg8::EpiConv, pg8::TileOrder, true>(F.lds, g, S, E);
         if (BOTH(8)) GRID_BAR();
     }
@@ -705,8 +742,8 @@
                 for (int j = 0; j < 8; ++j) { o0[j] = y0[j] * sigmoidf_(y0[j]) * y0[8 + j]; o1[j] = y1[j] * sigmoidf_(y1[j]) * y1[8 + j]; }
                 *(v4u*)(HACT + (size_t)(q * 128 + 0) * DFF + 8 * c8) = pack8(o0); *(v4u*)(HACT + (size_t)(q * 128 + 1) * DFF + 8 * c8) = pack8(o1); }
           VM_WAIT(); __syncthreads(); }
-        pg8::EpiRes E{out, out, DM};
-        pg8::gemm_phase<pg8::EpiRes, pg8::TileOrder, true>(F.lds, g, S, E);
+        pg8::EpiOut2 E{XB, out};
+        pg8::gemm_phase<pg8::EpiOut2, pg8::TileOrder, true>(F.lds, g, S, E);
     }
 #undef IN
 #undef BOTH
@@ -728,9 +765,16 @@
     for (int i = 0; i < 16; ++i) a.in[i] = d_in[i];
     a.out = (float*)d_out; a.ws = (unsigned char*)d_ws;
     for (int j = 0; j < 8; ++j) a.invf[j] = std::pow(500000.0, -(double)j / 8.0) / 6.283185307179586476925;
+#ifdef PROBE_PH
+#define PROBE_AFTER 1
+#endif
 #ifdef PROBE_HI
     a.ph_lo = 0; a.ph_hi = PROBE_HI; a.li = 1; hipLaunchKernelGGL(mega_fwd, dim3(grid), dim3(NTHR), LDS_BYTES, stream, a);
 #endif
-    if (MK_N_LAUNCHES == 1) { a.ph_lo = 0; a.ph_hi = N_PHASES; a.li = 0; hipLaunchKernelGGL(mega_fwd, dim3(grid), dim3(NTHR), LDS_BYTES, stream, a); }
+    if (MK_N_LAUNCHES == 1) { a.ph_lo = 0; a.ph_hi = N_PHASES; a.li = 0; hipLaunchKernelGGL(mega_fwd, dim3(grid), dim3(NTHR), LDS_BYTES, stream, a);
+#ifdef PROBE_AFTER
+        a.ph_lo = PROBE_PH; a.ph_hi = PROBE_PH + 1; a.li = 1; a.flags = PROBE_FL; hipLaunchKernelGGL(mega_fwd, dim3(grid), dim3(NTHR), LDS_BYTES, stream, a);
+#endif
+    }
     else for (int p = 0; p < N_PHASES; ++p) { a.ph_lo = p; a.ph_hi = p + 1; a.li = p; hipLaunchKernelGGL(mega_fwd, dim3(grid), dim3(NTHR), LDS_BYTES, stream, a); }
 }
```

New measurement: 1.083 ms. 1.04x faster.
